# Kernel optimization log

Measured on AMD Instinct MI355X. Metric: run time of the kernel, lower is better.

Reference implementation:

```python
"""One inference step (two trunk layers) of a hybrid decoder: gated parallel branches of
(A) a chunked causal gMLP spatial-gating mixer and (B) a LongNet-style mixture of causal
dilated sliding-window attentions, each branch widened with a SiLU gate path, merged by
per-channel sigmoid gates, adaLN-conditioned pre-RMSNorm residual sub-layers, final RMSNorm.

Inputs
  x_prompt (BATCH, SEQ, D_MODEL), positions 0..SEQ-1
  x_sample (DEC_BATCH, DEC_SEQ, D_MODEL), positions PAST_LEN..PAST_LEN+DEC_SEQ-1
  cache_kv_w128  (DEPTH, DEC_BATCH, min(128, PAST_LEN), 2, HEADS_PER_GROUP, HEAD_DIM)
  cache_kv_w512  (DEPTH, DEC_BATCH, min(512, PAST_LEN), 2, HEADS_PER_GROUP, HEAD_DIM)
  cache_kv_w2048 (DEPTH, DEC_BATCH, min(2048, PAST_LEN), 2, HEADS_PER_GROUP, HEAD_DIM)
      rotated keys [...,0,:,:] and values [...,1,:,:] of the last rows each dilation
      group can still read, in chronological order (row i = position PAST_LEN - n + i)
  c_prompt (BATCH, D_MODEL), c_sample (DEC_BATCH, D_MODEL) conditioning vectors
  weights stacked over DEPTH.
Output tuple
  (y_prompt      (BATCH, SEQ, D_MODEL),
   y_sample      (DEC_BATCH, DEC_SEQ, D_MODEL),
   kv_w128_p     (DEPTH, BATCH, min(128, SEQ), 2, HEADS_PER_GROUP, HEAD_DIM),
   kv_w512_p     (DEPTH, BATCH, min(512, SEQ), 2, HEADS_PER_GROUP, HEAD_DIM),
   kv_w2048_p    (DEPTH, BATCH, min(2048, SEQ), 2, HEADS_PER_GROUP, HEAD_DIM),
   kv_w128_s     (DEPTH, DEC_BATCH, DEC_SEQ, 2, HEADS_PER_GROUP, HEAD_DIM),
   kv_w512_s     (DEPTH, DEC_BATCH, DEC_SEQ, 2, HEADS_PER_GROUP, HEAD_DIM),
   kv_w2048_s    (DEPTH, DEC_BATCH, DEC_SEQ, 2, HEADS_PER_GROUP, HEAD_DIM),
   gm_v_s        (DEPTH, DEC_BATCH, DEC_SEQ, GM_WIDTH))  normalised gMLP v rows of the open chunk
"""
import jax, jax.numpy as jnp
from jax import lax

D_MODEL = 1024
BATCH = 16
SEQ = 2048
DEPTH = 2
DEC_BATCH = 32
DEC_SEQ = 8
PAST_LEN = 16384

GM_WIDTH = 1024
GM_GROUPS = 8
GM_GROUP_CH = GM_WIDTH // GM_GROUPS
CHUNK = 128
HEAD_DIM = 64
HEADS_PER_GROUP = 8
DIL_CONFIGS = ((128, 1), (512, 4), (2048, 16))
N_DIL = 3
ATT_QKV_WIDTH = N_DIL * HEADS_PER_GROUP * HEAD_DIM
ATT_OUT_WIDTH = HEADS_PER_GROUP * HEAD_DIM
BAND = 128
ROPE_THETA = 10000.0
RMS_EPS = 1e-6
LN_EPS = 1e-5
NEG = -1e30


def _proj_sizes():
    return (GM_WIDTH, GM_WIDTH, GM_WIDTH, ATT_QKV_WIDTH, ATT_QKV_WIDTH, ATT_QKV_WIDTH,
            ATT_OUT_WIDTH, D_MODEL, D_MODEL)


def split_projection(proj):
    parts, start = [], 0
    for size in _proj_sizes():
        parts.append(proj[..., start:start + size])
        start += size
    return parts


def rms_norm(x, g):
    xf = x.astype(jnp.float32)
    y = xf * lax.rsqrt(jnp.mean(xf * xf, axis=-1, keepdims=True) + RMS_EPS)
    return (y * g.astype(jnp.float32)).astype(x.dtype)


def layer_norm(x, g, b):
    xf = x.astype(jnp.float32)
    mu = jnp.mean(xf, axis=-1, keepdims=True)
    var = jnp.mean(jnp.square(xf - mu), axis=-1, keepdims=True)
    y = (xf - mu) * lax.rsqrt(var + LN_EPS) * g.astype(jnp.float32) + b.astype(jnp.float32)
    return y.astype(x.dtype)


def rope(x, pos):
    half = HEAD_DIM // 2
    inv_freq = ROPE_THETA ** (-jnp.arange(half, dtype=jnp.float32) / half)
    ang = pos.astype(jnp.float32)[:, None] * inv_freq[None, :]
    ang = ang.reshape(ang.shape[:1] + (1,) * (x.ndim - 3) + (half,))
    cos, sin = jnp.cos(ang), jnp.sin(ang)
    xf = x.astype(jnp.float32)
    x1, x2 = xf[..., :half], xf[..., half:]
    return jnp.concatenate([x1 * cos - x2 * sin, x2 * cos + x1 * sin], axis=-1).astype(x.dtype)


def dilated_band_attention(q, k, v, dil, n_back):
    '''Causal dilated window attention over a full sequence.
    q, k, v: (B, S, H, hd). Query t reads keys t - j*dil, j = 0..n_back (t - j*dil >= 0).
    Positions are regrouped by stride residue (t = i*dil + r) so each residue class is a
    contiguous subsequence with a plain band of n_back; the band is swept in BAND-query blocks
    that read their own and the previous key block. Returns out (B,S,H,hd) f32, lse (B,S,H) f32.'''
    B, S, H, hd = q.shape
    n = S // dil
    nb = -(-n // BAND)
    n_pad = nb * BAND

    def to_sub(a):
        return a.reshape(B, n, dil, H, hd).transpose(0, 2, 1, 3, 4)

    qs = jnp.pad(to_sub(q), ((0, 0), (0, 0), (0, n_pad - n), (0, 0), (0, 0)))
    kv_pad = ((0, 0), (0, 0), (BAND, n_pad - n), (0, 0), (0, 0))
    ks = jnp.pad(to_sub(k), kv_pad)
    vs = jnp.pad(to_sub(v), kv_pad)
    qb = qs.reshape(B, dil, nb, BAND, H, hd)

    def band(a):
        prev = a[:, :, :n_pad].reshape(B, dil, nb, BAND, H, hd)
        cur = a[:, :, BAND:].reshape(B, dil, nb, BAND, H, hd)
        return jnp.concatenate([prev, cur], axis=3)

    kb, vb = band(ks), band(vs)
    s = jnp.einsum('brnqhd,brnkhd->brnhqk', qb, kb,
                   preferred_element_type=jnp.float32) * (HEAD_DIM ** -0.5)
    blk = jnp.arange(nb)[:, None, None]
    qi = jnp.arange(BAND)[None, :, None]
    kj = jnp.arange(2 * BAND)[None, None, :]
    dist = qi + BAND - kj
    key_pos = blk * BAND - BAND + kj
    valid = (dist >= 0) & (dist <= n_back) & (key_pos >= 0)
    s = jnp.where(valid[None, None, :, None], s, NEG)
    lse = jax.nn.logsumexp(s, axis=-1)
    p = jnp.exp(s - lse[..., None])
    o = jnp.einsum('brnhqk,brnkhd->brnqhd', p.astype(vb.dtype), vb,
                   preferred_element_type=jnp.float32)
    o = o.reshape(B, dil, n_pad, H, hd)[:, :, :n].transpose(0, 2, 1, 3, 4).reshape(B, S, H, hd)
    lse = lse.transpose(0, 1, 2, 4, 3).reshape(B, dil, n_pad, H)[:, :, :n]
    lse = lse.transpose(0, 2, 1, 3).reshape(B, S, H)
    return o, lse


def dilated_gather_attention(q, k_all, v_all, dil, n_back):
    '''New queries q (B,T,H,hd) at the last T positions of k_all / v_all (B, n_prev+T, H, hd).
    Keys at distances 0, dil, ..., n_back*dil are gathered by stride.'''
    T = q.shape[1]
    n_prev = k_all.shape[1] - T
    idx = n_prev + jnp.arange(T)[:, None] - dil * jnp.arange(n_back + 1)[None, :]
    valid = idx >= 0
    idx = jnp.maximum(idx, 0)
    kg = jnp.take(k_all, idx, axis=1)
    vg = jnp.take(v_all, idx, axis=1)
    s = jnp.einsum('bthd,btjhd->bhtj', q, kg,
                   preferred_element_type=jnp.float32) * (HEAD_DIM ** -0.5)
    s = jnp.where(valid[None, None], s, NEG)
    lse = jax.nn.logsumexp(s, axis=-1)
    p = jnp.exp(s - lse[..., None])
    o = jnp.einsum('bhtj,btjhd->bthd', p.astype(vg.dtype), vg,
                   preferred_element_type=jnp.float32)
    return o, lse.transpose(0, 2, 1)


def combine_dilations(outs, lses):
    w = jax.nn.softmax(jnp.stack(lses, axis=0), axis=0)
    return jnp.sum(w[..., None] * jnp.stack(outs, axis=0), axis=0)


def gmlp_spatial_prompt(vn, wm, bs):
    B, S, _ = vn.shape
    vc = vn.reshape(B, S // CHUNK, CHUNK, GM_GROUPS, GM_GROUP_CH)
    y = jnp.einsum('gts,bcsgd->bctgd', wm.astype(vn.dtype), vc) + bs.T[:, :, None].astype(vn.dtype)
    return y.reshape(B, S, GM_WIDTH)


def gmlp_spatial_sample(vn, wm, bs):
    B, T, _ = vn.shape
    vc = vn.reshape(B, T, GM_GROUPS, GM_GROUP_CH)
    y = jnp.einsum('gts,bsgd->btgd', wm[:, :T, :T].astype(vn.dtype), vc) + bs.T[:T, :, None].astype(vn.dtype)
    return y.reshape(B, T, GM_WIDTH)


def mixer_layer(x, c, pos, att_core, gm_spatial, w_ada, b_ada, norm_g, w_in,
                gm_ln_g, gm_ln_b, w_gm_out, w_att_out, w_o):
    Bx, S, _ = x.shape
    mod = jnp.dot(jax.nn.silu(c), w_ada) + b_ada
    shift, scale, gate = jnp.split(mod, 3, axis=-1)
    h = rms_norm(x, norm_g) * (1.0 + scale[:, None]) + shift[:, None]
    u, v, z_a, q, k, val, z_b, g_a, g_b = split_projection(jnp.dot(h, w_in))
    vn = layer_norm(jax.nn.gelu(v), gm_ln_g, gm_ln_b)
    y_a = jax.nn.gelu(u) * gm_spatial(vn) * jax.nn.silu(z_a)
    shp = (Bx, S, N_DIL, HEADS_PER_GROUP, HEAD_DIM)
    q = rope(q.reshape(shp), pos)
    k = rope(k.reshape(shp), pos)
    val = val.reshape(shp)
    y_b = att_core(q, k, val).astype(x.dtype).reshape(Bx, S, ATT_OUT_WIDTH) * jax.nn.silu(z_b)
    merged = (jax.nn.sigmoid(g_a) * jnp.dot(y_a, w_gm_out)
              + jax.nn.sigmoid(g_b) * jnp.dot(y_b, w_att_out))
    x = x + gate[:, None] * jnp.dot(merged, w_o)
    return x, k, val, vn


def setup_inputs(seed: int = 0) -> dict:
    key = jax.random.key(seed)
    ks = jax.random.split(key, 24)
    f32 = jnp.float32

    def nrm(k, shape, scale):
        return scale * jax.random.normal(k, shape, f32)

    in_width = sum(_proj_sizes())
    cshape = lambda win: (DEPTH, DEC_BATCH, min(win, PAST_LEN), 2, HEADS_PER_GROUP, HEAD_DIM)
    return {
        'x_prompt': nrm(ks[0], (BATCH, SEQ, D_MODEL), 1.0),
        'x_sample': nrm(ks[1], (DEC_BATCH, DEC_SEQ, D_MODEL), 1.0),
        'cache_kv_w128': nrm(ks[2], cshape(128), 1.0),
        'cache_kv_w512': nrm(ks[3], cshape(512), 1.0),
        'cache_kv_w2048': nrm(ks[4], cshape(2048), 1.0),
        'c_prompt': nrm(ks[5], (BATCH, D_MODEL), 1.0),
        'c_sample': nrm(ks[6], (DEC_BATCH, D_MODEL), 1.0),
        'w_ada': nrm(ks[7], (DEPTH, D_MODEL, 3 * D_MODEL), 0.5 * D_MODEL ** -0.5),
        'b_ada': nrm(ks[8], (DEPTH, 3 * D_MODEL), 0.01),
        'norm_g': 1.0 + nrm(ks[9], (DEPTH, D_MODEL), 0.05),
        'w_in': nrm(ks[10], (DEPTH, D_MODEL, in_width), D_MODEL ** -0.5),
        'gm_ln_g': 1.0 + nrm(ks[11], (DEPTH, GM_WIDTH), 0.05),
        'gm_ln_b': nrm(ks[12], (DEPTH, GM_WIDTH), 0.02),
        'gm_ws': nrm(ks[13], (DEPTH, GM_GROUPS, CHUNK, CHUNK), CHUNK ** -0.5),
        'gm_bs': 1.0 + nrm(ks[14], (DEPTH, GM_GROUPS, CHUNK), 0.1),
        'w_gm_out': nrm(ks[15], (DEPTH, GM_WIDTH, D_MODEL), GM_WIDTH ** -0.5),
        'w_att_out': nrm(ks[16], (DEPTH, ATT_OUT_WIDTH, D_MODEL), ATT_OUT_WIDTH ** -0.5),
        'w_o': nrm(ks[17], (DEPTH, D_MODEL, D_MODEL), D_MODEL ** -0.5),
        'final_g': 1.0 + nrm(ks[18], (D_MODEL,), 0.05),
    }


def reference(x_prompt, x_sample, cache_kv_w128, cache_kv_w512, cache_kv_w2048,
              c_prompt, c_sample, w_ada, b_ada, norm_g, w_in, gm_ln_g, gm_ln_b,
              gm_ws, gm_bs, w_gm_out, w_att_out, w_o, final_g):
    caches = (cache_kv_w128, cache_kv_w512, cache_kv_w2048)
    S = x_prompt.shape[1]
    T = x_sample.shape[1]
    pos_p = jnp.arange(S, dtype=jnp.int32)
    pos_s = PAST_LEN + jnp.arange(T, dtype=jnp.int32)
    causal = jnp.tril(jnp.ones((CHUNK, CHUNK), dtype=bool))
    xp, xs = x_prompt, x_sample
    new_p = [[] for _ in DIL_CONFIGS]
    new_s = [[] for _ in DIL_CONFIGS]
    gm_v_rows = []
    for l in range(DEPTH):
        wm = jnp.where(causal, gm_ws[l], 0.0)
        bs = gm_bs[l]
        lw = (w_ada[l], b_ada[l], norm_g[l], w_in[l], gm_ln_g[l], gm_ln_b[l],
              w_gm_out[l], w_att_out[l], w_o[l])

        def att_prompt(q, k, v):
            outs, lses = [], []
            for g, (win, dil) in enumerate(DIL_CONFIGS):
                o, lse = dilated_band_attention(q[:, :, g], k[:, :, g], v[:, :, g], dil, win // dil)
                outs.append(o)
                lses.append(lse)
            return combine_dilations(outs, lses)

        def att_sample(q, k, v, layer=l):
            outs, lses = [], []
            for g, (win, dil) in enumerate(DIL_CONFIGS):
                buf = caches[g][layer]
                k_all = jnp.concatenate([buf[:, :, 0], k[:, :, g]], axis=1)
                v_all = jnp.concatenate([buf[:, :, 1], v[:, :, g]], axis=1)
                o, lse = dilated_gather_attention(q[:, :, g], k_all, v_all, dil, win // dil)
                outs.append(o)
                lses.append(lse)
            return combine_dilations(outs, lses)

        xp, kp, vp, _ = mixer_layer(xp, c_prompt, pos_p, att_prompt,
                                    lambda vn: gmlp_spatial_prompt(vn, wm, bs), *lw)
        xs, ks_, vs_, vn_s = mixer_layer(xs, c_sample, pos_s, att_sample,
                                         lambda vn: gmlp_spatial_sample(vn, wm, bs), *lw)
        for g, (win, dil) in enumerate(DIL_CONFIGS):
            n_keep = min(win, S)
            new_p[g].append(jnp.stack([kp[:, S - n_keep:, g], vp[:, S - n_keep:, g]], axis=2))
            new_s[g].append(jnp.stack([ks_[:, :, g], vs_[:, :, g]], axis=2))
        gm_v_rows.append(vn_s)

    y_prompt = rms_norm(xp, final_g)
    y_sample = rms_norm(xs, final_g)
    kv_w128_p = jnp.stack(new_p[0])
    kv_w512_p = jnp.stack(new_p[1])
    kv_w2048_p = jnp.stack(new_p[2])
    kv_w128_s = jnp.stack(new_s[0])
    kv_w512_s = jnp.stack(new_s[1])
    kv_w2048_s = jnp.stack(new_s[2])
    gm_v_s = jnp.stack(gm_v_rows)
    return (y_prompt, y_sample, kv_w128_p, kv_w512_p, kv_w2048_p,
            kv_w128_s, kv_w512_s, kv_w2048_s, gm_v_s)
```

## Files before the change

### kernel.hip

```cpp
#include <hip/hip_runtime.h>
#include <hip/hip_cooperative_groups.h>
#include <cstdio>
#include <cstdint>
#include <cmath>
namespace cg = cooperative_groups;

constexpr int D = 1024, SEQ = 2048, NBATCH = 16, MP = NBATCH * SEQ, DBATCH = 32, TDEC = 8, MS = DBATCH * TDEC, MROWS = MP + MS;
constexpr int NPROJ = 10240, NCOND = 48, PAST = 16384;
constexpr int C_U = 0, C_V = 1024, C_ZA = 2048, C_Q = 3072, C_K = 4608, C_VAL = 6144, C_ZB = 7680, C_GA = 8192, C_GB = 9216;
constexpr size_t O_Y = 0, O_KVP0 = (size_t)MROWS * 1024, O_KVP1 = O_KVP0 + 4194304, O_KVP2 = O_KVP1 + 16777216, O_KVS0 = O_KVP2 + 67108864,
                 O_KVS1 = O_KVS0 + 524288, O_KVS2 = O_KVS1 + 524288, O_GMV = O_KVS2 + 524288, O_TOTAL = O_GMV + 524288;

typedef unsigned short bf16;
typedef float f32x4 __attribute__((ext_vector_type(4)));
typedef float f32x2 __attribute__((ext_vector_type(2)));
typedef unsigned u32x4 __attribute__((ext_vector_type(4)));
typedef unsigned u32x2 __attribute__((ext_vector_type(2)));
#define LAS __attribute__((address_space(3)))

__device__ __forceinline__ float sigmoidf_(float z) { return __builtin_amdgcn_rcpf(1.0f + __builtin_amdgcn_exp2f(-1.4426950408889634f * z)); }
__device__ __forceinline__ float siluf_(float z) { return z * sigmoidf_(z); }
__device__ __forceinline__ float geluf_(float x) { return x * sigmoidf_(1.5957691216057308f * (x + 0.044715f * x * x * x)); }
__device__ __forceinline__ unsigned f2bf(float f) { unsigned u = __builtin_bit_cast(unsigned, f); return (u + 0x7fffu + ((u >> 16) & 1u)) >> 16; }
__device__ __forceinline__ unsigned pk2(float lo, float hi) { return f2bf(lo) | (f2bf(hi) << 16); }
__device__ __forceinline__ float bflo(unsigned w) { return __builtin_bit_cast(float, w << 16); }
__device__ __forceinline__ float bfhi(unsigned w) { return __builtin_bit_cast(float, w & 0xffff0000u); }
__device__ __forceinline__ float bf2f(bf16 b) { return __builtin_bit_cast(float, (unsigned)b << 16); }
__device__ __forceinline__ int cond_row(int m) { return m < MP ? (m >> 11) : NBATCH + ((m - MP) >> 3); }

__device__ __forceinline__ float* kv_out_ptr(float* out_, int l, int m, int g, int kvsel) {
    if (m >= MP) { const int r = m - MP; const size_t off = (g == 0 ? O_KVS0 : g == 1 ? O_KVS1 : O_KVS2); return out_ + off + (((size_t)l * MS + r) * 2 + kvsel) * 512; }
    const int b = m >> 11, t = m & 2047; const int nk = g == 0 ? 128 : g == 1 ? 512 : 2048; const int i = t - (SEQ - nk); if (i < 0) return nullptr;
    const size_t off = (g == 0 ? O_KVP0 : g == 1 ? O_KVP1 : O_KVP2); return out_ + off + ((((size_t)l * NBATCH + b) * nk + i) * 2 + kvsel) * 512;
}
constexpr size_t MiB = 1u << 20;
constexpr size_t WS_MOD = 1 * MiB, WS_ROPE = 3 * MiB, WS_WTIN = 4 * MiB, WS_WTGM = 44 * MiB, WS_WTATT = 48 * MiB, WS_WTO = 50 * MiB, WS_WMB = 55 * MiB,
                 WS_H = 56 * MiB, WS_YA = 122 * MiB, WS_YB = 188 * MiB, WS_OG = 222 * MiB, WS_LSE = 320 * MiB, WS_MERGED = 324 * MiB,
                 WS_T = 390 * MiB, WS_X = 520 * MiB,
                 WS_UZ = 650 * MiB, WS_GV = 715 * MiB, WS_Q = 780 * MiB, WS_K = 877 * MiB, WS_V = 974 * MiB, WS_ZB = 1071 * MiB, WS_SGA = 1104 * MiB, WS_SGB = 1169 * MiB, WS_END = 1234 * MiB;
__host__ __device__ __forceinline__ int proj_src_col32(int nb) {
    const int pn = nb >> 3, wb = nb & 7, bj = wb >> 2, q4 = wb & 3;
    if (pn < 8) return (bj ? C_ZA : C_U) + 128 * pn + 32 * q4;
    if (pn < 12) return C_V + 256 * (pn - 8) + 32 * wb;
    if (pn < 18) return C_Q + (4 * (pn - 12) + q4) * 64 + 32 * bj;
    if (pn < 24) return C_K + (4 * (pn - 18) + q4) * 64 + 32 * bj;
    if (pn < 30) return C_VAL + 256 * (pn - 24) + 32 * wb;
    if (pn < 32) return C_ZB + 256 * (pn - 30) + 32 * wb;
    if (pn < 36) return C_GA + 256 * (pn - 32) + 32 * wb;
    return C_GB + 256 * (pn - 36) + 32 * wb;
}

namespace pg8 {
#define PG8_LAS __attribute__((address_space(3)))
typedef unsigned short bf16_t;
typedef short bf16x8 __attribute__((ext_vector_type(8)));
typedef float f32x4 __attribute__((ext_vector_type(4)));
typedef unsigned u32x4 __attribute__((ext_vector_type(4)));
constexpr int BM = 256, BK = 64, HALF = 128, HTB = HALF * BK * 2  , STAGE_BYTES = 8 * HTB, NXCD = 8, WGM = 8;

__host__ __device__ __forceinline__ int lds_byte(int r, int c) { const int st = (r >> 4) * 2 + (c >> 5), rr = r & 15, cc = c & 31, ob = rr * 64 + cc * 2; return st * 1024 + (ob ^ (((ob >> 9) & 1) << 5)); }
__host__ __device__ __forceinline__ void stage_rc(int b, int& R, int& C) { const int st = b / 1024, sb = b % 1024, swz = sb ^ (((sb >> 9) & 1) << 5); R = (st >> 1) * 16 + swz / 64; C = (st & 1) * 32 + (swz % 64) / 2; }
__host__ __device__ __forceinline__ int perm32(int rho) { const int n = rho >> 4, i = rho & 15; return 8 * (i >> 2) + 4 * n + (i & 3); }

struct Unit { int pm, pn; };
struct Gemm { const bf16_t* A; const bf16_t* Bt; int M, N, K; };

struct StaticOrder {
    int nM, nN, nwg, G, c;
    __host__ __device__ void init(int M, int N, int G_, int c_) { nM = M / BM; nN = N / BM; nwg = nM * nN; G = G_; c = c_; }
    __host__ __device__ bool next(int i, Unit& u) const {
        const long L = (long)i * G + c; if (L >= nwg) return false;
        int wgid = (int)L; { const int q = nwg / NXCD, r = nwg % NXCD, xcd = wgid % NXCD, off = wgid / NXCD; wgid = (xcd < r ? xcd * (q + 1) : r * (q + 1) + (xcd - r) * q) + off; }
        const int nig = WGM * nN, gid = wgid / nig, fm = gid * WGM, gsz = (nM - fm) < WGM ? (nM - fm) : WGM;
        u.pm = fm + ((wgid % nig) % gsz); u.pn = (wgid % nig) / gsz; return true;
    }
    __device__ __forceinline__ void a_ready(const Unit&) const {}
    __device__ __forceinline__ void done(const Unit&) const {}
};

__device__ __forceinline__ unsigned cvt_pk_bf16(float lo, float hi) { unsigned r; asm volatile("v_cvt_pk_bf16_f32 %0, %1, %2" : "=v"(r) : "v"(lo), "v"(hi)); return r; }
typedef float f32x2 __attribute__((ext_vector_type(2)));
__device__ __forceinline__ u32x4 pack8(const f32x4 a, const f32x4 b) { u32x4 w; w.x = cvt_pk_bf16(a[0], a[1]); w.y = cvt_pk_bf16(a[2], a[3]); w.z = cvt_pk_bf16(b[0], b[1]); w.w = cvt_pk_bf16(b[2], b[3]); return w; }
struct EpiProj {
    static constexpr bool PERM = true, AFTER_DRAIN = false;
    unsigned char* ws; float* out; int l;
    __device__ __forceinline__ void operator()(const f32x4 (&acc)[2][2][4][2], const Unit& u, int wr, int wc, int fr, int fq) const {
        const int pn = u.pn, row0 = u.pm * BM + wr * 64 + fr;
        if (pn < 8) {
            bf16_t* O = (bf16_t*)(ws + ::WS_UZ) + 128 * pn + 32 * wc + 8 * fq;
#pragma unroll
            for (int ai = 0; ai < 2; ++ai)
#pragma unroll
                for (int m = 0; m < 4; ++m) { f32x4 r0, r1;
#pragma unroll
                    for (int j = 0; j < 4; ++j) { r0[j] = ::geluf_(acc[ai][0][m][0][j]) * ::siluf_(acc[ai][1][m][0][j]); r1[j] = ::geluf_(acc[ai][0][m][1][j]) * ::siluf_(acc[ai][1][m][1][j]); }
                    *(u32x4*)(O + (size_t)(row0 + ai * HALF + m * 16) * 1024) = pack8(r0, r1); }
        } else if (pn < 12 || pn >= 30) {
            const int kind = pn < 12 ? 0 : pn < 32 ? 1 : 2;
            bf16_t* O; int ld;
            if (pn < 12) { O = (bf16_t*)(ws + ::WS_GV) + 256 * (pn - 8); ld = 1024; } else if (pn < 32) { O = (bf16_t*)(ws + ::WS_ZB) + 256 * (pn - 30); ld = 512; }
            else if (pn < 36) { O = (bf16_t*)(ws + ::WS_SGA) + 256 * (pn - 32); ld = 1024; } else { O = (bf16_t*)(ws + ::WS_SGB) + 256 * (pn - 36); ld = 1024; }
            O += 32 * wc + 8 * fq;
#pragma unroll
            for (int ai = 0; ai < 2; ++ai)
#pragma unroll
                for (int m = 0; m < 4; ++m)
#pragma unroll
                    for (int bj = 0; bj < 2; ++bj) { f32x4 r0, r1;
#pragma unroll
                        for (int j = 0; j < 4; ++j) { const float x0 = acc[ai][bj][m][0][j], x1 = acc[ai][bj][m][1][j];
                            r0[j] = kind == 0 ? ::geluf_(x0) : kind == 1 ? ::siluf_(x0) : ::sigmoidf_(x0); r1[j] = kind == 0 ? ::geluf_(x1) : kind == 1 ? ::siluf_(x1) : ::sigmoidf_(x1); }
                        *(u32x4*)(O + (size_t)(row0 + ai * HALF + m * 16) * ld + bj * HALF) = pack8(r0, r1); }
        } else if (pn < 24) {
            const bool isk = pn >= 18; const int head = 4 * (isk ? pn - 18 : pn - 12) + wc;
            bf16_t* O = (bf16_t*)(ws + (isk ? ::WS_K : ::WS_Q)) + head * 64 + 8 * fq;
            const f32x2* rt = (const f32x2*)(ws + ::WS_ROPE);
#pragma unroll
            for (int ai = 0; ai < 2; ++ai)
#pragma unroll
                for (int m = 0; m < 4; ++m) { const int row = row0 + ai * HALF + m * 16; const int pi = row < ::MP ? (row & 2047) : ::SEQ + ((row - ::MP) & 7);
                    const f32x4* cp = (const f32x4*)(rt + pi * 32 + 8 * fq); const f32x4 cs0 = cp[0], cs1 = cp[1], cs2 = cp[2], cs3 = cp[3];
                    const f32x4 xa = acc[ai][0][m][0], xb = acc[ai][0][m][1], ya = acc[ai][1][m][0], yb = acc[ai][1][m][1];
                    f32x4 o1a, o1b, o2a, o2b;
                    o1a[0] = xa[0] * cs0[0] - ya[0] * cs0[1]; o2a[0] = ya[0] * cs0[0] + xa[0] * cs0[1]; o1a[1] = xa[1] * cs0[2] - ya[1] * cs0[3]; o2a[1] = ya[1] * cs0[2] + xa[1] * cs0[3];
                    o1a[2] = xa[2] * cs1[0] - ya[2] * cs1[1]; o2a[2] = ya[2] * cs1[0] + xa[2] * cs1[1]; o1a[3] = xa[3] * cs1[2] - ya[3] * cs1[3]; o2a[3] = ya[3] * cs1[2] + xa[3] * cs1[3];
                    o1b[0] = xb[0] * cs2[0] - yb[0] * cs2[1]; o2b[0] = yb[0] * cs2[0] + xb[0] * cs2[1]; o1b[1] = xb[1] * cs2[2] - yb[1] * cs2[3]; o2b[1] = yb[1] * cs2[2] + xb[1] * cs2[3];
                    o1b[2] = xb[2] * cs3[0] - yb[2] * cs3[1]; o2b[2] = yb[2] * cs3[0] + xb[2] * cs3[1]; o1b[3] = xb[3] * cs3[2] - yb[3] * cs3[3]; o2b[3] = yb[3] * cs3[2] + xb[3] * cs3[3];
                    bf16_t* op = O + (size_t)row * 1536; *(u32x4*)op = pack8(o1a, o1b); *(u32x4*)(op + 32) = pack8(o2a, o2b);
                    if (isk) { float* ko = ::kv_out_ptr(out, l, row, head >> 3, 0); if (ko) { ko += (head & 7) * 64 + 8 * fq; *(f32x4*)ko = o1a; *(f32x4*)(ko + 4) = o1b; *(f32x4*)(ko + 32) = o2a; *(f32x4*)(ko + 36) = o2b; } } }
        } else {
            bf16_t* O = (bf16_t*)(ws + ::WS_V) + 256 * (pn - 24) + 32 * wc + 8 * fq;
#pragma unroll
            for (int ai = 0; ai < 2; ++ai)
#pragma unroll
                for (int m = 0; m < 4; ++m) { const int row = row0 + ai * HALF + m * 16;
#pragma unroll
                    for (int bj = 0; bj < 2; ++bj) { const int col = 256 * (pn - 24) + bj * HALF + 32 * wc + 8 * fq;
                        *(u32x4*)(O + (size_t)row * 1536 + bj * HALF) = pack8(acc[ai][bj][m][0], acc[ai][bj][m][1]);
                        float* vo = ::kv_out_ptr(out, l, row, col >> 9, 1); if (vo) { vo += col & 511; *(f32x4*)vo = acc[ai][bj][m][0]; *(f32x4*)(vo + 4) = acc[ai][bj][m][1]; } } }
        }
    }
};
struct EpiGate1 {
    static constexpr bool PERM = false, AFTER_DRAIN = false;
    float* Tq; const bf16_t* G; int ldg;
    __device__ __forceinline__ void operator()(const f32x4 (&acc)[2][2][4][2], const Unit& u, int wr, int wc, int fr, int fq) const {
        const int row0 = u.pm * BM + wr * 64 + fr, col0 = u.pn * BM + wc * 32 + 4 * fq;
#pragma unroll
        for (int ai = 0; ai < 2; ++ai)
#pragma unroll
            for (int m = 0; m < 4; ++m) { const size_t r = (size_t)(row0 + ai * HALF + m * 16);
#pragma unroll
                for (int bj = 0; bj < 2; ++bj)
#pragma unroll
                    for (int n = 0; n < 2; ++n) { const int c = col0 + bj * HALF + n * 16; const u32x2 gw = *(const u32x2*)(G + r * ldg + c);
                        f32x4 o; o[0] = ::bflo(gw.x) * acc[ai][bj][m][n][0]; o[1] = ::bfhi(gw.x) * acc[ai][bj][m][n][1];
                        o[2] = ::bflo(gw.y) * acc[ai][bj][m][n][2]; o[3] = ::bfhi(gw.y) * acc[ai][bj][m][n][3];
                        *(f32x4*)(Tq + r * 1024 + c) = o; } }
    }
};
struct EpiGate2 {
    static constexpr bool PERM = false, AFTER_DRAIN = false;
    const float* Tq; const bf16_t* G; int ldg; bf16_t* O;
    __device__ __forceinline__ void operator()(const f32x4 (&acc)[2][2][4][2], const Unit& u, int wr, int wc, int fr, int fq) const {
        const int row0 = u.pm * BM + wr * 64 + fr, col0 = u.pn * BM + wc * 32 + 4 * fq;
#pragma unroll
        for (int ai = 0; ai < 2; ++ai)
#pragma unroll
            for (int m = 0; m < 4; ++m) { const size_t r = (size_t)(row0 + ai * HALF + m * 16);
#pragma unroll
                for (int bj = 0; bj < 2; ++bj)
#pragma unroll
                    for (int n = 0; n < 2; ++n) { const int c = col0 + bj * HALF + n * 16; const u32x2 gw = *(const u32x2*)(G + r * ldg + c); const f32x4 t = *(const f32x4*)(Tq + r * 1024 + c);
                        const float o0 = t[0] + ::bflo(gw.x) * acc[ai][bj][m][n][0], o1 = t[1] + ::bfhi(gw.x) * acc[ai][bj][m][n][1];
                        const float o2 = t[2] + ::bflo(gw.y) * acc[ai][bj][m][n][2], o3 = t[3] + ::bfhi(gw.y) * acc[ai][bj][m][n][3];
                        u32x2 w; w.x = cvt_pk_bf16(o0, o1); w.y = cvt_pk_bf16(o2, o3); *(u32x2*)(O + r * 1024 + c) = w; } }
    }
};
struct EpiResid {
    static constexpr bool PERM = false, AFTER_DRAIN = false;
    const float* xp; const float* xs; const float* gate  ; float* xo;
    __device__ __forceinline__ void operator()(const f32x4 (&acc)[2][2][4][2], const Unit& u, int wr, int wc, int fr, int fq) const {
        const int row0 = u.pm * BM + wr * 64 + fr, col0 = u.pn * BM + wc * 32 + 4 * fq;
#pragma unroll
        for (int ai = 0; ai < 2; ++ai)
#pragma unroll
            for (int m = 0; m < 4; ++m) { const int r = row0 + ai * HALF + m * 16; const float* xr = r < ::MP ? xp + (size_t)r * 1024 : xs + (size_t)(r - ::MP) * 1024;
                const float* gr = gate + (size_t)::cond_row(r) * 3072;
#pragma unroll
                for (int bj = 0; bj < 2; ++bj)
#pragma unroll
                    for (int n = 0; n < 2; ++n) { const int c = col0 + bj * HALF + n * 16; const f32x4 xv = *(const f32x4*)(xr + c), gv = *(const f32x4*)(gr + c);
                        *(f32x4*)(xo + (size_t)r * 1024 + c) = xv + gv * acc[ai][bj][m][n]; } }
    }
};
template <class Epi, class Sched, bool ALIGN_EPI = false, bool SP2 = false>
__device__ __forceinline__ void gemm_phase(PG8_LAS unsigned char* lds, const Gemm g, const Sched& S, const Epi& E) {
    int tid_ = threadIdx.x; asm volatile("" : "+v"(tid_));
    const int tid = tid_, wid = __builtin_amdgcn_readfirstlane(tid >> 6), lane = tid & 63, wr = wid >> 2, wc = wid & 3, fr = lane & 15, fq = lane >> 4;
    const int K = g.K, nt = K / BK;
    unsigned voffA[2], voffB[2];
#pragma unroll
    for (int i = 0; i < 2; ++i) { int R, C; stage_rc(tid * 16 + i * 8192, R, C); const int Rb = Epi::PERM ? ((R & ~31) + perm32(R & 31)) : R;
        voffA[i] = (unsigned)(R * K + C) * 2u; voffB[i] = (unsigned)(Rb * K + C) * 2u; }
    const size_t kstep = (size_t)(BK * 2);
    const size_t hstep = (size_t)HALF * K * 2;
    const size_t tstep = 2 * hstep;
    const unsigned ldsw = (unsigned)wid * 1024u;
    const int aoff = lds_byte(wr * 64 + fr, fq * 8), boff = lds_byte(wc * 32 + fr, fq * 8);
#define PG8_SA(b, h) (((b) * 2 + (h)) * HTB)
#define PG8_SB(b, h) ((4 + (b) * 2 + (h)) * HTB)
#define PG8_STAGE(bufoff, gbase, voff) do { _Pragma("unroll") for (int _i = 0; _i < 2; ++_i) \
        __builtin_amdgcn_global_load_lds((const unsigned*)((const char*)(gbase) + (voff)[_i]), (PG8_LAS unsigned*)(lds + (bufoff) + ldsw + _i * 8192), 16, 0, 0); } while (0)
#define PG8_LDA(dst, b, h) do { _Pragma("unroll") for (int m = 0; m < 4; ++m) _Pragma("unroll") for (int k = 0; k < 2; ++k) dst[m][k] = *(const PG8_LAS bf16x8*)(lds + PG8_SA(b, h) + aoff + m * 2048 + k * 1024); } while (0)
#define PG8_LDB(dst, b, h) do { _Pragma("unroll") for (int n = 0; n < 2; ++n) _Pragma("unroll") for (int k = 0; k < 2; ++k) dst[n][k] = *(const PG8_LAS bf16x8*)(lds + PG8_SB(b, h) + boff + n * 2048 + k * 1024); } while (0)
#define PG8_MMA(ai, bj, At, Bt) do { __builtin_amdgcn_s_setprio(1); _Pragma("unroll") for (int m = 0; m < 4; ++m) _Pragma("unroll") for (int n = 0; n < 2; ++n) _Pragma("unroll") for (int k = 0; k < 2; ++k) \
        acc[ai][bj][m][n] = __builtin_amdgcn_mfma_f32_16x16x32_bf16(Bt[n][k], At[m][k], acc[ai][bj][m][n], 0, 0, 0); __builtin_amdgcn_s_setprio(0); } while (0)
#define PG8_WAIT_V(n) asm volatile("s_waitcnt vmcnt(" #n ")" ::: "memory")
#define PG8_WAIT_L(n) asm volatile("s_waitcnt lgkmcnt(" #n ")" ::: "memory")
#define PG8_BAR __builtin_amdgcn_s_barrier()
#define PG8_SCHED __builtin_amdgcn_sched_barrier(0)
    Unit cur, nxt; int ui = 0;
    if (!S.next(0, cur)) return;
    f32x4 acc[2][2][4][2];
#pragma unroll
    for (int a = 0; a < 2; ++a)
#pragma unroll
        for (int b = 0; b < 2; ++b)
#pragma unroll
            for (int m = 0; m < 4; ++m)
#pragma unroll
                for (int n = 0; n < 2; ++n) acc[a][b][m][n] = (f32x4){0.f, 0.f, 0.f, 0.f};
    bf16x8 At[4][2], B0[2][2], B1[2][2];
    const char* cA = (const char*)g.A + (size_t)cur.pm * tstep; const char* cB = (const char*)g.Bt + (size_t)cur.pn * tstep;
    S.a_ready(cur);
    if constexpr (SP2) {
        PG8_STAGE(PG8_SB(0, 0), cB, voffB); PG8_STAGE(PG8_SB(0, 1), cB + hstep, voffB); PG8_STAGE(PG8_SA(0, 0), cA, voffA); PG8_STAGE(PG8_SA(0, 1), cA + hstep, voffA);
        if (wr == 1) PG8_BAR;
        PG8_WAIT_V(2); PG8_BAR;
        PG8_STAGE(PG8_SB(1, 0), cB + kstep, voffB); PG8_STAGE(PG8_SA(1, 0), cA + kstep, voffA); PG8_STAGE(PG8_SB(1, 1), cB + hstep + kstep, voffB);
        PG8_WAIT_V(6); PG8_BAR;
    } else {
        PG8_STAGE(PG8_SB(0, 0), cB, voffB); PG8_STAGE(PG8_SA(0, 0), cA, voffA); PG8_STAGE(PG8_SB(0, 1), cB + hstep, voffB); PG8_STAGE(PG8_SA(0, 1), cA + hstep, voffA);
        if (wr == 1) PG8_BAR;
        PG8_WAIT_V(4); PG8_BAR;
        PG8_STAGE(PG8_SB(1, 0), cB + kstep, voffB); PG8_STAGE(PG8_SA(1, 0), cA + kstep, voffA); PG8_STAGE(PG8_SB(1, 1), cB + hstep + kstep, voffB);
        PG8_WAIT_V(6); PG8_BAR;
    }
    for (;;) {
        const bool has_next = S.next(ui + 1, nxt);
        const char* nA = has_next ? (const char*)g.A + (size_t)nxt.pm * tstep : cA; const char* nB = has_next ? (const char*)g.Bt + (size_t)nxt.pn * tstep : cB;
        for (int t = 0; t < nt; t += 2) {
            const bool last = (t == nt - 2);
            const char* a1 = cA + (size_t)(t + 1) * kstep;
            const char* a2 = last ? nA : cA + (size_t)(t + 2) * kstep; const char* b2 = last ? nB : cB + (size_t)(t + 2) * kstep;
            const char* a3 = a2 + kstep; const char* b3 = b2 + kstep;
            if (last && has_next) S.a_ready(nxt);
            if constexpr (SP2) {
            PG8_LDB(B0, 0, 0); PG8_LDB(B1, 0, 1); PG8_SCHED; PG8_LDA(At, 0, 0); PG8_STAGE(PG8_SA(1, 1), a1 + hstep, voffA);
            PG8_WAIT_V(8); PG8_WAIT_L(0); PG8_BAR; PG8_MMA(0, 0, At, B0); PG8_MMA(0, 1, At, B1); PG8_BAR; PG8_SCHED;
            PG8_LDA(At, 0, 1); PG8_STAGE(PG8_SB(0, 0), b2, voffB); PG8_STAGE(PG8_SB(0, 1), b2 + hstep, voffB); PG8_STAGE(PG8_SA(0, 0), a2, voffA);
            PG8_WAIT_V(8); PG8_WAIT_L(0); PG8_BAR; PG8_MMA(1, 0, At, B0); PG8_MMA(1, 1, At, B1); PG8_BAR; PG8_SCHED;
            PG8_LDB(B0, 1, 0); PG8_LDB(B1, 1, 1); PG8_SCHED; PG8_LDA(At, 1, 0); PG8_STAGE(PG8_SA(0, 1), a2 + hstep, voffA);
            PG8_WAIT_V(8); PG8_WAIT_L(0); PG8_BAR; PG8_MMA(0, 0, At, B0); PG8_MMA(0, 1, At, B1); PG8_BAR; PG8_SCHED;
            PG8_LDA(At, 1, 1); PG8_STAGE(PG8_SB(1, 0), b3, voffB); PG8_STAGE(PG8_SB(1, 1), b3 + hstep, voffB); PG8_STAGE(PG8_SA(1, 0), a3, voffA);
            PG8_WAIT_V(8); PG8_WAIT_L(0); PG8_BAR; PG8_MMA(1, 0, At, B0); PG8_MMA(1, 1, At, B1); PG8_BAR; PG8_SCHED;
            } else {
            PG8_LDB(B0, 0, 0); PG8_SCHED; PG8_LDA(At, 0, 0); PG8_STAGE(PG8_SA(1, 1), a1 + hstep, voffA);
            PG8_WAIT_L(8); PG8_BAR; PG8_WAIT_L(0); PG8_MMA(0, 0, At, B0); PG8_BAR; PG8_SCHED;
            PG8_LDB(B1, 0, 1); PG8_STAGE(PG8_SB(0, 0), b2, voffB);
            PG8_BAR; PG8_WAIT_L(0); PG8_MMA(0, 1, At, B1); PG8_BAR;
            PG8_LDA(At, 0, 1); PG8_STAGE(PG8_SA(0, 0), a2, voffA);
            PG8_BAR; PG8_WAIT_L(0); PG8_MMA(1, 0, At, B0); PG8_BAR; PG8_SCHED;
            PG8_STAGE(PG8_SB(0, 1), b2 + hstep, voffB);
            PG8_WAIT_V(6); PG8_BAR; PG8_MMA(1, 1, At, B1); PG8_BAR;
            PG8_LDB(B0, 1, 0); PG8_SCHED; PG8_LDA(At, 1, 0); PG8_STAGE(PG8_SA(0, 1), a2 + hstep, voffA);
            PG8_WAIT_L(8); PG8_BAR; PG8_WAIT_L(0); PG8_MMA(0, 0, At, B0); PG8_BAR; PG8_SCHED;
            PG8_LDB(B1, 1, 1); PG8_STAGE(PG8_SB(1, 0), b3, voffB);
            PG8_BAR; PG8_WAIT_L(0); PG8_MMA(0, 1, At, B1); PG8_BAR;
            PG8_LDA(At, 1, 1); PG8_STAGE(PG8_SA(1, 0), a3, voffA);
            PG8_BAR; PG8_WAIT_L(0); PG8_MMA(1, 0, At, B0); PG8_BAR; PG8_SCHED;
            PG8_STAGE(PG8_SB(1, 1), b3 + hstep, voffB);
            PG8_WAIT_V(6); PG8_BAR; PG8_MMA(1, 1, At, B1); PG8_BAR;
            }
        }
        if constexpr (ALIGN_EPI) { if (wr == 0) PG8_BAR; }
        if constexpr (!Epi::AFTER_DRAIN) { E(acc, cur, wr, wc, fr, fq); S.done(cur); }
        if (!has_next) break;
#pragma unroll
        for (int a = 0; a < 2; ++a)
#pragma unroll
            for (int b = 0; b < 2; ++b)
#pragma unroll
                for (int m = 0; m < 4; ++m)
#pragma unroll
                    for (int n = 0; n < 2; ++n) acc[a][b][m][n] = (f32x4){0.f, 0.f, 0.f, 0.f};
        cur = nxt; cA = nA; cB = nB; ++ui;
        if constexpr (ALIGN_EPI) { if (wr == 1) PG8_BAR; }
    }
    PG8_WAIT_V(0);
    if constexpr (!ALIGN_EPI) { if (wr == 0) PG8_BAR; }
    PG8_BAR;
    if constexpr (Epi::AFTER_DRAIN) { E.fused(acc, cur, wr, wc, fr, fq, lds, wid, lane); S.done(cur); }
#undef PG8_SA
#undef PG8_SB
#undef PG8_STAGE
#undef PG8_LDA
#undef PG8_LDB
#undef PG8_MMA
#undef PG8_WAIT_V
#undef PG8_WAIT_L
#undef PG8_BAR
#undef PG8_SCHED
}
}

constexpr size_t OG_STRIDE = (size_t)MROWS * 512;
constexpr size_t LSE_STRIDE = (size_t)MROWS * 8;
constexpr int LDS_BYTES = 147456;
constexpr int NTHREADS = 512;

struct Args {
    const float* x_prompt; const float* x_sample; const float* cache0; const float* cache1; const float* cache2; const float* c_prompt; const float* c_sample;
    const float* w_ada; const float* b_ada; const float* norm_g; const float* w_in; const float* gm_ln_g; const float* gm_ln_b; const float* gm_ws; const float* gm_bs;
    const float* w_gm_out; const float* w_att_out; const float* w_o; const float* final_g;
    float* out; unsigned char* ws;
};
constexpr int PTAB_OFF = 131072 + 1024;
struct PT {
    LAS const unsigned long long* t;
    __device__ __forceinline__ unsigned long long g(int i) const { const unsigned long long v = t[i]; const unsigned lo = __builtin_amdgcn_readfirstlane((unsigned)v), hi = __builtin_amdgcn_readfirstlane((unsigned)(v >> 32)); return ((unsigned long long)hi << 32) | lo; }
#define GASP(v) ((__attribute__((address_space(1))) unsigned char*)(v))
#define PTF(name, idx) __device__ __forceinline__ const float* name() const { return (const float*)GASP(g(idx)); }
    PTF(x_prompt, 0) PTF(x_sample, 1) PTF(cache0, 2) PTF(cache1, 3) PTF(cache2, 4) PTF(c_prompt, 5) PTF(c_sample, 6) PTF(w_ada, 7) PTF(b_ada, 8) PTF(norm_g, 9) PTF(w_in, 10)
    PTF(gm_ln_g, 11) PTF(gm_ln_b, 12) PTF(gm_ws, 13) PTF(gm_bs, 14) PTF(w_gm_out, 15) PTF(w_att_out, 16) PTF(w_o, 17) PTF(final_g, 18)
#undef PTF
    __device__ __forceinline__ float* out() const { return (float*)GASP(g(19)); }
    __device__ __forceinline__ unsigned char* ws() const { return (unsigned char*)GASP(g(20)); }
};
__device__ const float INV_FREQ[32] = {1.000000000e+00f, 7.498942614e-01f, 5.623413324e-01f, 4.216965139e-01f, 3.162277639e-01f, 2.371373773e-01f, 1.778279394e-01f, 1.333521307e-01f, 1.000000015e-01f, 7.498941571e-02f, 5.623413250e-02f, 4.216965288e-02f, 3.162277490e-02f, 2.371373773e-02f, 1.778279431e-02f, 1.333521493e-02f, 9.999999776e-03f, 7.498941850e-03f, 5.623413250e-03f, 4.216964822e-03f, 3.162277630e-03f, 2.371373586e-03f, 1.778279431e-03f, 1.333521446e-03f, 1.000000047e-03f, 7.498942432e-04f, 5.623413017e-04f, 4.216965172e-04f, 3.162277571e-04f, 2.371373703e-04f, 1.778279402e-04f, 1.333521504e-04f};

__device__ __forceinline__ float wave_sum(float v) {
#pragma unroll
    for (int o = 1; o < 64; o <<= 1) v += __shfl_xor(v, o);
    return v;
}

template <bool PROJ_ORDER> __device__ __forceinline__ void p0_transpose_item(const float* W, int K, int N, bf16* WT, LAS float* scr, int item, int lane) {
    const int nblk = N / 32, kb = item / nblk, nb = item % nblk, k0 = 64 * kb, n0 = 32 * nb, ns = PROJ_ORDER ? proj_src_col32(nb) : n0;
#pragma unroll 8
    for (int i = 0; i < 32; ++i) { const int kk = 2 * i + (lane >> 5); scr[kk * 33 + (lane & 31)] = W[(size_t)(k0 + kk) * N + ns + (lane & 31)]; }
    asm volatile("s_waitcnt lgkmcnt(0)" ::: "memory");
    const int c = lane & 7;
#pragma unroll
    for (int j = 0; j < 4; ++j) { const int n = (lane >> 3) + 8 * j; const LAS float* s = scr + (8 * c) * 33 + n;
        u32x4 o; o.x = pk2(s[0 * 33], s[1 * 33]); o.y = pk2(s[2 * 33], s[3 * 33]); o.z = pk2(s[4 * 33], s[5 * 33]); o.w = pk2(s[6 * 33], s[7 * 33]);
        *(u32x4*)(WT + (size_t)(n0 + n) * K + k0 + 8 * c) = o; }
    asm volatile("s_waitcnt lgkmcnt(0)" ::: "memory");
}

__device__ __forceinline__ void p0_mod_item(const PT& a, LAS unsigned char* lds, int item, int tid) {
    const float* c_prompt_ = a.c_prompt(); const float* c_sample_ = a.c_sample(); const float* w_ada_ = a.w_ada(); const float* b_ada_ = a.b_ada(); unsigned char* ws_ = a.ws();
    const int wave = tid >> 6, lane = tid & 63;
    const int rg = item % 3; const int r2 = item / 3; const int cb = r2 % 48; const int l = r2 / 48;
    const int row0 = rg * 16, col = cb * 64 + lane, k0 = wave * 128;
    LAS float* tab = (LAS float*)(lds + wave * 8192);
    for (int e = lane; e < 2048; e += 64) { const int rr = e >> 7, kk = e & 127; const int cr = row0 + rr;
        const float* cp = cr < NBATCH ? c_prompt_ + (size_t)cr * 1024 : c_sample_ + (size_t)(cr - NBATCH) * 1024; tab[e] = siluf_(cp[k0 + kk]); }
    asm volatile("s_waitcnt lgkmcnt(0)" ::: "memory");
    float acc[16];
#pragma unroll
    for (int r = 0; r < 16; ++r) acc[r] = 0.f;
    const float* wp = w_ada_ + (size_t)l * 1024 * 3072 + (size_t)k0 * 3072 + col;
#pragma unroll 2
    for (int kk = 0; kk < 128; kk += 4) {
        const float w0 = wp[(size_t)(kk + 0) * 3072], w1 = wp[(size_t)(kk + 1) * 3072], w2 = wp[(size_t)(kk + 2) * 3072], w3 = wp[(size_t)(kk + 3) * 3072];
#pragma unroll
        for (int r = 0; r < 16; ++r) { const f32x4 t = *(const LAS f32x4*)(tab + r * 128 + kk); acc[r] += (t[0] * w0 + t[1] * w1) + (t[2] * w2 + t[3] * w3); }
    }
    LAS float* red = (LAS float*)(lds + 65536);
#pragma unroll
    for (int r = 0; r < 16; ++r) red[(wave * 16 + r) * 64 + lane] = acc[r];
    __syncthreads();
    float* mod = (float*)(ws_ + WS_MOD);
    for (int e = tid; e < 1024; e += NTHREADS) { const int rr = e >> 6, cc = e & 63; float s = 0.f;
#pragma unroll
        for (int w = 0; w < 8; ++w) s += red[(w * 16 + rr) * 64 + cc];
        const int colg = cb * 64 + cc; mod[((size_t)l * NCOND + row0 + rr) * 3072 + colg] = s + b_ada_[l * 3072 + colg]; }
    __syncthreads();
}

__device__ __forceinline__ void p0_phase(const PT& a, LAS unsigned char* lds, int tid, int bid, int G) {
    const float* w_in_ = a.w_in(); const float* w_gm_out_ = a.w_gm_out(); const float* w_att_out_ = a.w_att_out(); const float* w_o_ = a.w_o(); unsigned char* ws_ = a.ws();
    const int wave = tid >> 6, lane = tid & 63;
    for (int it = bid; it < 288; it += G) p0_mod_item(a, lds, it, tid);
    { f32x2* rt = (f32x2*)(ws_ + WS_ROPE);
      for (int e = bid * NTHREADS + tid; e < 2056 * 32; e += G * NTHREADS) { const int pi = e >> 5, i = e & 31; const int pos = pi < SEQ ? pi : PAST + (pi - SEQ);
          const float ang = (float)pos * INV_FREQ[i]; const double rv = (double)ang * 0.15915494309189535; const float f = (float)(rv - rint(rv));
          f32x2 cs; cs.x = __builtin_amdgcn_cosf(f); cs.y = __builtin_amdgcn_sinf(f); rt[e] = cs; } }
    { const float* gm_ws_ = a.gm_ws(); bf16* wmb = (bf16*)(ws_ + WS_WMB);
      for (int e = bid * NTHREADS + tid; e < 2 * 8 * 16384; e += G * NTHREADS) { const int sidx = e & 127, tt = (e >> 7) & 127; wmb[e] = sidx <= tt ? (bf16)f2bf(gm_ws_[e]) : (bf16)0; } }
    LAS float* scr = (LAS float*)(lds + wave * 16384);
    const int gw = bid * 8 + wave, NGW = G * 8;
    constexpr int I_IN = 16 * 320, I_GM = 16 * 32, I_ATT = 8 * 32, I_O = 16 * 32, I_L = I_IN + I_GM + I_ATT + I_O;
    for (int it = gw; it < 2 * I_L; it += NGW) {
        const int l = it / I_L; int r = it % I_L;
        if (r < I_IN) { p0_transpose_item<true>(w_in_ + (size_t)l * 1024 * NPROJ, 1024, NPROJ, (bf16*)(ws_ + WS_WTIN) + (size_t)l * NPROJ * 1024, scr, r, lane); continue; } r -= I_IN;
        if (r < I_GM) { p0_transpose_item<false>(w_gm_out_ + (size_t)l * 1024 * 1024, 1024, 1024, (bf16*)(ws_ + WS_WTGM) + (size_t)l * 1024 * 1024, scr, r, lane); continue; } r -= I_GM;
        if (r < I_ATT) { p0_transpose_item<false>(w_att_out_ + (size_t)l * 512 * 1024, 512, 1024, (bf16*)(ws_ + WS_WTATT) + (size_t)l * 1024 * 512, scr, r, lane); continue; } r -= I_ATT;
        p0_transpose_item<false>(w_o_ + (size_t)l * 1024 * 1024, 1024, 1024, (bf16*)(ws_ + WS_WTO) + (size_t)l * 1024 * 1024, scr, r, lane);
    }
}

__device__ __forceinline__ void norm_phase(const PT& a, int l  , const float* xbuf  , int tid, int bid, int G) {
    const float* x_prompt_ = a.x_prompt(); const float* x_sample_ = a.x_sample(); const float* norm_g_ = a.norm_g(); const float* final_g_ = a.final_g(); float* out_ = a.out(); unsigned char* ws_ = a.ws();
    const int wave = tid >> 6, lane = tid & 63; const int gw = bid * 8 + wave, NGW = G * 8;
    const float* mod = (const float*)(ws_ + WS_MOD);
    bf16* H = (bf16*)(ws_ + WS_H);
    for (int m = gw; m < MROWS; m += NGW) {
        const float* xr = xbuf ? xbuf + (size_t)m * 1024 : (m < MP ? x_prompt_ + (size_t)m * 1024 : x_sample_ + (size_t)(m - MP) * 1024);
        f32x4 v[4]; float ss = 0.f;
#pragma unroll
        for (int j = 0; j < 4; ++j) { v[j] = *(const f32x4*)(xr + 4 * lane + 256 * j); ss += (v[j][0] * v[j][0] + v[j][1] * v[j][1]) + (v[j][2] * v[j][2] + v[j][3] * v[j][3]); }
        const float rstd = 1.0f / sqrtf(wave_sum(ss) * (1.0f / 1024.0f) + 1e-6f);
        if (l < 2) {
            const float* mr = mod + ((size_t)l * NCOND + cond_row(m)) * 3072;
#pragma unroll
            for (int j = 0; j < 4; ++j) { const int c = 4 * lane + 256 * j; const f32x4 g = *(const f32x4*)(norm_g_ + l * 1024 + c), sh = *(const f32x4*)(mr + c), sc = *(const f32x4*)(mr + 1024 + c);
                const f32x4 h = (v[j] * rstd) * g * (sc + 1.0f) + sh; u32x2 w; w.x = pk2(h[0], h[1]); w.y = pk2(h[2], h[3]); *(u32x2*)(H + (size_t)m * 1024 + c) = w; }
        } else {
#pragma unroll
            for (int j = 0; j < 4; ++j) { const int c = 4 * lane + 256 * j; const f32x4 g = *(const f32x4*)(final_g_ + c); *(f32x4*)(out_ + O_Y + (size_t)m * 1024 + c) = (v[j] * rstd) * g; }
        }
    }
}

typedef short bf16x8_t __attribute__((ext_vector_type(8)));
typedef float f32x16 __attribute__((ext_vector_type(16)));
typedef short s16x4_t __attribute__((ext_vector_type(4)));
__device__ __forceinline__ s16x4_t vtr(LAS const unsigned char* p) { return __builtin_bit_cast(s16x4_t, __builtin_amdgcn_ds_read_tr16_b64_v4i16((LAS s16x4_t*)p)); }
__device__ __forceinline__ void spatial_item(const PT& a, int l, int ci, LAS unsigned char* lds, int tid) {
    unsigned char* ws_ = a.ws(); const float* lng_ = a.gm_ln_g() + l * 1024; const float* lnb_ = a.gm_ln_b() + l * 1024; const float* bs_ = a.gm_bs() + (size_t)l * 1024; float* out_ = a.out();
    const int wave = __builtin_amdgcn_readfirstlane(tid >> 6), lane = tid & 63;
    const int m0 = ci < 256 ? ci * 128 : MP + (ci - 256) * 8, nrows = ci < 256 ? 128 : 8;
    const bf16* GV = (const bf16*)(ws_ + WS_GV); const bf16* UZ = (const bf16*)(ws_ + WS_UZ); bf16* YA = (bf16*)(ws_ + WS_YA);
    LAS f32x2* stat = (LAS f32x2*)(lds + 131072);
    { const int nper = nrows >> 3;
      for (int rr = 0; rr < nper; ++rr) { const int row = wave * nper + rr; const bf16* pr = GV + (size_t)(m0 + row) * 1024;
          float gv[16]; float sm = 0.f;
#pragma unroll
          for (int j = 0; j < 2; ++j) { const u32x4 w = *(const u32x4*)(pr + 8 * lane + 512 * j);
              gv[8 * j + 0] = bflo(w.x); gv[8 * j + 1] = bfhi(w.x); gv[8 * j + 2] = bflo(w.y); gv[8 * j + 3] = bfhi(w.y);
              gv[8 * j + 4] = bflo(w.z); gv[8 * j + 5] = bfhi(w.z); gv[8 * j + 6] = bflo(w.w); gv[8 * j + 7] = bfhi(w.w); }
#pragma unroll
          for (int i = 0; i < 16; ++i) sm += gv[i];
          const float mu = wave_sum(sm) * (1.0f / 1024.0f); float q = 0.f;
#pragma unroll
          for (int i = 0; i < 16; ++i) { const float dlt = gv[i] - mu; q += dlt * dlt; }
          const float rstd = 1.0f / sqrtf(wave_sum(q) * (1.0f / 1024.0f) + 1e-5f);
          if (lane == 0) stat[row] = (f32x2){mu, rstd};
          if (nrows == 8) {
#pragma unroll
              for (int j = 0; j < 2; ++j) { const int c = 8 * lane + 512 * j; float o[8];
#pragma unroll
                  for (int i = 0; i < 8; ++i) o[i] = (gv[8 * j + i] - mu) * rstd * lng_[c + i] + lnb_[c + i];
                  float* go = out_ + O_GMV + ((size_t)l * MS + (m0 - MP + row)) * 1024 + c; *(f32x4*)go = (f32x4){o[0], o[1], o[2], o[3]}; *(f32x4*)(go + 4) = (f32x4){o[4], o[5], o[6], o[7]}; } }
      } }
    __syncthreads();
    { const int g = wave, t32 = lane & 31, hi = lane >> 5; LAS unsigned char* img = lds + wave * 16384;
      const bf16* wmb = (const bf16*)(ws_ + WS_WMB) + ((size_t)l * 8 + g) * 16384;
      for (int hf = 0; hf < 2; ++hf) { const int col0 = g * 128 + hf * 64, c = lane & 7;
          float lg[8], lb[8];
#pragma unroll
          for (int i = 0; i < 8; ++i) { lg[i] = lng_[col0 + 8 * c + i]; lb[i] = lnb_[col0 + 8 * c + i]; }
#pragma unroll 4
          for (int i = 0; i < 16; ++i) { const int row = 8 * i + (lane >> 3); u32x4 w = (u32x4){0u, 0u, 0u, 0u};
              if (row < nrows) { const u32x4 x = *(const u32x4*)(GV + (size_t)(m0 + row) * 1024 + col0 + 8 * c); const f32x2 st = stat[row];
                  w.x = pk2((bflo(x.x) - st.x) * st.y * lg[0] + lb[0], (bfhi(x.x) - st.x) * st.y * lg[1] + lb[1]);
                  w.y = pk2((bflo(x.y) - st.x) * st.y * lg[2] + lb[2], (bfhi(x.y) - st.x) * st.y * lg[3] + lb[3]);
                  w.z = pk2((bflo(x.z) - st.x) * st.y * lg[4] + lb[4], (bfhi(x.z) - st.x) * st.y * lg[5] + lb[5]);
                  w.w = pk2((bflo(x.w) - st.x) * st.y * lg[6] + lb[6], (bfhi(x.w) - st.x) * st.y * lg[7] + lb[7]); }
              *(LAS u32x4*)(img + (c >> 2) * 8192 + row * 64 + (c & 3) * 16) = w; }
          const int gidx = lane >> 4, qp = (lane & 15) >> 2, pp = lane & 3;
          LAS const unsigned char* rp = img + (8 * (gidx >> 1) + qp) * 64 + (16 * (gidx & 1) + 4 * pp) * 2;
          const int ntt = nrows == 128 ? 4 : 1;
#pragma unroll
          for (int tt = 0; tt < 4; ++tt) { if (tt < ntt) {
              bf16x8_t bfr[8];
#pragma unroll
              for (int ks = 0; ks < 2 * tt + 2; ++ks) bfr[ks] = *(const bf16x8_t*)(wmb + (size_t)(32 * tt + t32) * 128 + 16 * ks + 8 * hi);
              const int t = 32 * tt + t32; const float bsv = bs_[g * 128 + (t < 128 ? t : 0)];
#pragma unroll
              for (int dhh = 0; dhh < 2; ++dhh) { f32x16 acc;
#pragma unroll
                  for (int j = 0; j < 16; ++j) acc[j] = 0.f;
#pragma unroll
                  for (int ks = 0; ks < 2 * tt + 2; ++ks) { const s16x4_t lo = vtr(rp + dhh * 8192 + ks * 1024), hi4 = vtr(rp + dhh * 8192 + ks * 1024 + 256);
                      const bf16x8_t af = (bf16x8_t){lo[0], lo[1], lo[2], lo[3], hi4[0], hi4[1], hi4[2], hi4[3]};
                      acc = __builtin_amdgcn_mfma_f32_32x32x16_bf16(af, bfr[ks], acc, 0, 0, 0); }
                  if (t < nrows) { const size_t m = (size_t)(m0 + t);
#pragma unroll
                      for (int j4 = 0; j4 < 4; ++j4) { const int dcol = col0 + dhh * 32 + 8 * j4 + 4 * hi;
                          const u32x2 uw = *(const u32x2*)(UZ + m * 1024 + dcol);
                          u32x2 o; o.x = pk2(bflo(uw.x) * (acc[4 * j4 + 0] + bsv), bfhi(uw.x) * (acc[4 * j4 + 1] + bsv)); o.y = pk2(bflo(uw.y) * (acc[4 * j4 + 2] + bsv), bfhi(uw.y) * (acc[4 * j4 + 3] + bsv));
                          *(u32x2*)(YA + m * 1024 + dcol) = o; } }
              } } }
      } }
    __syncthreads();
}
__device__ __forceinline__ void spatial_phase(const PT& a, int l, LAS unsigned char* lds, int tid, int bid, int G) {
    for (int it = bid; it < 256 + DBATCH; it += G) spatial_item(a, l, it, lds, tid);
}

__device__ __forceinline__ int crow(int j, int hi) { return (j & 3) + 8 * (j >> 2) + 4 * hi; }
__device__ __forceinline__ unsigned cvtpk(float lo, float hi) { unsigned r; asm volatile("v_cvt_pk_bf16_f32 %0, %1, %2" : "=v"(r) : "v"(lo), "v"(hi)); return r; }
constexpr float ATT_SCALE2 = 0.125f * 1.4426950408889634f;

template <int NT> __device__ __forceinline__ void attn_unit(const bf16* Qb, const bf16* Kb, const bf16* Vb, int pitch, int dil, int r, int qt, bf16* Og, float* Lg, LAS unsigned char* vst, int lane) {
    const int q32 = lane & 31, hi = lane >> 5;
    const size_t qtok = (size_t)((32 * qt + q32) * dil + r);
    bf16x8_t qf[4];
#pragma unroll
    for (int ks = 0; ks < 4; ++ks) qf[ks] = *(const bf16x8_t*)(Qb + qtok * pitch + 16 * ks + 8 * hi);
    f32x16 st[NT];
#pragma unroll
    for (int ti = 0; ti < NT; ++ti) { const int kt = qt - (NT - 1) + ti;
        const bf16* kp = Kb + (size_t)((32 * kt + q32) * dil + r) * pitch + 8 * hi;
        const bf16x8_t k0 = *(const bf16x8_t*)kp, k1 = *(const bf16x8_t*)(kp + 16), k2 = *(const bf16x8_t*)(kp + 32), k3 = *(const bf16x8_t*)(kp + 48);
        f32x16 acc;
#pragma unroll
        for (int j = 0; j < 16; ++j) acc[j] = 0.f;
        acc = __builtin_amdgcn_mfma_f32_32x32x16_bf16(k0, qf[0], acc, 0, 0, 0); acc = __builtin_amdgcn_mfma_f32_32x32x16_bf16(k1, qf[1], acc, 0, 0, 0);
        acc = __builtin_amdgcn_mfma_f32_32x32x16_bf16(k2, qf[2], acc, 0, 0, 0); acc = __builtin_amdgcn_mfma_f32_32x32x16_bf16(k3, qf[3], acc, 0, 0, 0);
#pragma unroll
        for (int j = 0; j < 16; ++j) { const int cr = crow(j, hi); bool valid = true;
            if (NT == 5 && ti == 0) valid = cr >= q32;
            if (ti == NT - 1) valid = valid && (cr <= q32);
            st[ti][j] = valid ? acc[j] * ATT_SCALE2 : -1e30f; }
    }
    float mx = -1e30f;
#pragma unroll
    for (int ti = 0; ti < NT; ++ti)
#pragma unroll
        for (int j = 0; j < 16; ++j) mx = fmaxf(mx, st[ti][j]);
    mx = fmaxf(mx, __shfl_xor(mx, 32));
    float lsum = 0.f;
#pragma unroll
    for (int ti = 0; ti < NT; ++ti)
#pragma unroll
        for (int j = 0; j < 16; ++j) { st[ti][j] = __builtin_amdgcn_exp2f(st[ti][j] - mx); lsum += st[ti][j]; }
    lsum += __shfl_xor(lsum, 32);
    f32x16 o[2];
#pragma unroll
    for (int j = 0; j < 16; ++j) { o[0][j] = 0.f; o[1][j] = 0.f; }
#pragma unroll
    for (int ti = 0; ti < NT; ++ti) { const int kt = qt - (NT - 1) + ti; LAS unsigned char* img = vst + (ti & 1) * 4096;
#pragma unroll
        for (int jj = 0; jj < 4; ++jj) { const int key = 8 * jj + (lane >> 3), c = lane & 7;
            const u32x4 vv = *(const u32x4*)(Vb + (size_t)((32 * kt + key) * dil + r) * pitch + 8 * c);
            *(LAS u32x4*)(img + (c >> 2) * 2048 + key * 64 + (c & 3) * 16) = vv; }
#pragma unroll
        for (int ks2 = 0; ks2 < 2; ++ks2) {
            u32x4 pw; pw.x = cvtpk(st[ti][8 * ks2 + 0], st[ti][8 * ks2 + 1]); pw.y = cvtpk(st[ti][8 * ks2 + 2], st[ti][8 * ks2 + 3]); pw.z = cvtpk(st[ti][8 * ks2 + 4], st[ti][8 * ks2 + 5]); pw.w = cvtpk(st[ti][8 * ks2 + 6], st[ti][8 * ks2 + 7]);
            const bf16x8_t pf = __builtin_bit_cast(bf16x8_t, pw);
            const int gidx = lane >> 4, qp = (lane & 15) >> 2, pp = lane & 3;
            LAS const unsigned char* rp = img + (16 * ks2 + 4 * (gidx >> 1) + qp) * 64 + (16 * (gidx & 1) + 4 * pp) * 2;
#pragma unroll
            for (int dh = 0; dh < 2; ++dh) { const s16x4_t lo = vtr(rp + dh * 2048), hi4 = vtr(rp + dh * 2048 + 8 * 64);
                const bf16x8_t vf = (bf16x8_t){lo[0], lo[1], lo[2], lo[3], hi4[0], hi4[1], hi4[2], hi4[3]};
                o[dh] = __builtin_amdgcn_mfma_f32_32x32x16_bf16(vf, pf, o[dh], 0, 0, 0); }
        }
    }
    const float inv = 1.0f / lsum; bf16* op = Og + qtok * 512;
#pragma unroll
    for (int dh = 0; dh < 2; ++dh)
#pragma unroll
        for (int j4 = 0; j4 < 4; ++j4) { u32x2 w; w.x = cvtpk(o[dh][4 * j4 + 0] * inv, o[dh][4 * j4 + 1] * inv); w.y = cvtpk(o[dh][4 * j4 + 2] * inv, o[dh][4 * j4 + 3] * inv);
            *(u32x2*)(op + 32 * dh + 8 * j4 + 4 * hi) = w; }
    if (hi == 0) Lg[qtok * 8] = (mx + __builtin_amdgcn_logf(lsum)) * 0.6931471805599453f;
}

__device__ __forceinline__ void attn_prompt_item(const PT& a, int item, LAS unsigned char* lds, int tid) {
    unsigned char* ws_ = a.ws();
    const int wave = __builtin_amdgcn_readfirstlane(tid >> 6), lane = tid & 63; const int c = item & 3, h = (item >> 2) & 7, b = item >> 5;
    const size_t qoff = (size_t)b * SEQ * 1536 + h * 64; bf16* OG = (bf16*)(ws_ + WS_OG) + (size_t)b * SEQ * 512 + h * 64; float* LSE = (float*)(ws_ + WS_LSE) + (size_t)b * SEQ * 8 + h;
    LAS unsigned char* vst = lds + wave * 8192;
    for (int i = 0; i < 6; ++i) { const int u = wave + 8 * i, g = u >> 4, j = u & 15;
        int dil, r, qt; if (g == 0) { dil = 1; r = 0; qt = 16 * c + j; } else if (g == 1) { dil = 4; r = j >> 2; qt = 4 * c + (j & 3); } else { dil = 16; r = j; qt = c; }
        const bf16* Qb = (const bf16*)(ws_ + WS_Q) + qoff + g * 512; const bf16* Kb = (const bf16*)(ws_ + WS_K) + qoff + g * 512; const bf16* Vb = (const bf16*)(ws_ + WS_V) + qoff + g * 512;
        bf16* Og = OG + (size_t)g * OG_STRIDE; float* Lg = LSE + (size_t)g * LSE_STRIDE;
        const int nt = qt >= 4 ? 5 : qt + 1;
        switch (nt) {
            case 1: attn_unit<1>(Qb, Kb, Vb, 1536, dil, r, qt, Og, Lg, vst, lane); break;
            case 2: attn_unit<2>(Qb, Kb, Vb, 1536, dil, r, qt, Og, Lg, vst, lane); break;
            case 3: attn_unit<3>(Qb, Kb, Vb, 1536, dil, r, qt, Og, Lg, vst, lane); break;
            case 4: attn_unit<4>(Qb, Kb, Vb, 1536, dil, r, qt, Og, Lg, vst, lane); break;
            default: attn_unit<5>(Qb, Kb, Vb, 1536, dil, r, qt, Og, Lg, vst, lane); break;
        }
    }
    __syncthreads();
    { const size_t t = (size_t)(512 * c + tid); const float l0 = LSE[t * 8], l1 = LSE[LSE_STRIDE + t * 8], l2 = LSE[2 * LSE_STRIDE + t * 8];
      const float mx = fmaxf(l0, fmaxf(l1, l2)); float w0 = __expf(l0 - mx), w1 = __expf(l1 - mx), w2 = __expf(l2 - mx); const float inv = 1.0f / (w0 + w1 + w2); w0 *= inv; w1 *= inv; w2 *= inv;
      const bf16* zp = (const bf16*)(ws_ + WS_ZB) + ((size_t)b * SEQ + t) * 512 + h * 64; bf16* yp = (bf16*)(ws_ + WS_YB) + ((size_t)b * SEQ + t) * 512 + h * 64;
#pragma unroll 2
      for (int k8 = 0; k8 < 8; ++k8) {
          const u32x4 a0 = *(const u32x4*)(OG + t * 512 + 8 * k8), a1 = *(const u32x4*)(OG + OG_STRIDE + t * 512 + 8 * k8), a2 = *(const u32x4*)(OG + 2 * OG_STRIDE + t * 512 + 8 * k8), zb = *(const u32x4*)(zp + 8 * k8);
          u32x4 o;
          o.x = pk2((w0 * bflo(a0.x) + w1 * bflo(a1.x) + w2 * bflo(a2.x)) * bflo(zb.x), (w0 * bfhi(a0.x) + w1 * bfhi(a1.x) + w2 * bfhi(a2.x)) * bfhi(zb.x));
          o.y = pk2((w0 * bflo(a0.y) + w1 * bflo(a1.y) + w2 * bflo(a2.y)) * bflo(zb.y), (w0 * bfhi(a0.y) + w1 * bfhi(a1.y) + w2 * bfhi(a2.y)) * bfhi(zb.y));
          o.z = pk2((w0 * bflo(a0.z) + w1 * bflo(a1.z) + w2 * bflo(a2.z)) * bflo(zb.z), (w0 * bfhi(a0.z) + w1 * bfhi(a1.z) + w2 * bfhi(a2.z)) * bfhi(zb.z));
          o.w = pk2((w0 * bflo(a0.w) + w1 * bflo(a1.w) + w2 * bflo(a2.w)) * bflo(zb.w), (w0 * bfhi(a0.w) + w1 * bfhi(a1.w) + w2 * bfhi(a2.w)) * bfhi(zb.w));
          *(u32x4*)(yp + 8 * k8) = o; }
    }
}

__device__ __forceinline__ void attn_sample_item(const PT& a, int l, int item, LAS unsigned char* lds, int tid) {
    unsigned char* ws_ = a.ws(); const float* cache0_ = a.cache0(); const float* cache1_ = a.cache1(); const float* cache2_ = a.cache2();
    const int wave = __builtin_amdgcn_readfirstlane(tid >> 6), lane = tid & 63; const int b = item >> 3, t = item & 7; const int h = lane >> 3, ds = (lane & 7) * 8;
    const bf16* QA = (const bf16*)(ws_ + WS_Q); const bf16* KA = (const bf16*)(ws_ + WS_K); const bf16* VA = (const bf16*)(ws_ + WS_V); const size_t m = (size_t)MP + item;
    LAS float* PO = (LAS float*)(lds + 65536); LAS float* PM = (LAS float*)(lds + 65536 + 49152); LAS float* PL = PM + 192;
    for (int g = 0; g < 3; ++g) { const int dil = g == 0 ? 1 : g == 1 ? 4 : 16, nprev = 128 * dil;
        const float* cache = (g == 0 ? cache0_ : g == 1 ? cache1_ : cache2_) + ((size_t)l * DBATCH + b) * nprev * 1024;
        float q[8]; { const u32x4 w = *(const u32x4*)(QA + m * 1536 + g * 512 + h * 64 + ds);
            q[0] = bflo(w.x) * ATT_SCALE2; q[1] = bfhi(w.x) * ATT_SCALE2; q[2] = bflo(w.y) * ATT_SCALE2; q[3] = bfhi(w.y) * ATT_SCALE2; q[4] = bflo(w.z) * ATT_SCALE2; q[5] = bfhi(w.z) * ATT_SCALE2; q[6] = bflo(w.w) * ATT_SCALE2; q[7] = bfhi(w.w) * ATT_SCALE2; }
        float o[8];
#pragma unroll
        for (int i = 0; i < 8; ++i) o[i] = 0.f;
        float mx = -1e30f, lsum = 0.f;
        const int j0 = wave == 0 ? 0 : 16 * wave + 1, j1 = 16 * wave + 16;
        for (int jb = j0; jb <= j1; jb += 8) {
            float kf[8][8], vf[8][8];
#pragma unroll
            for (int u = 0; u < 8; ++u) { const int j = jb + u <= j1 ? jb + u : j1; const int idx = nprev + t - dil * j;
                if (idx >= nprev) { const size_t ko = ((size_t)MP + b * 8 + (idx - nprev)) * 1536 + g * 512 + h * 64 + ds; const u32x4 kw = *(const u32x4*)(KA + ko), vw = *(const u32x4*)(VA + ko);
                    kf[u][0] = bflo(kw.x); kf[u][1] = bfhi(kw.x); kf[u][2] = bflo(kw.y); kf[u][3] = bfhi(kw.y); kf[u][4] = bflo(kw.z); kf[u][5] = bfhi(kw.z); kf[u][6] = bflo(kw.w); kf[u][7] = bfhi(kw.w);
                    vf[u][0] = bflo(vw.x); vf[u][1] = bfhi(vw.x); vf[u][2] = bflo(vw.y); vf[u][3] = bfhi(vw.y); vf[u][4] = bflo(vw.z); vf[u][5] = bfhi(vw.z); vf[u][6] = bflo(vw.w); vf[u][7] = bfhi(vw.w);
                } else { const float* kp = cache + (size_t)idx * 1024 + h * 64 + ds; const f32x4 k0 = *(const f32x4*)kp, k1 = *(const f32x4*)(kp + 4), v0 = *(const f32x4*)(kp + 512), v1 = *(const f32x4*)(kp + 516);
                    kf[u][0] = k0[0]; kf[u][1] = k0[1]; kf[u][2] = k0[2]; kf[u][3] = k0[3]; kf[u][4] = k1[0]; kf[u][5] = k1[1]; kf[u][6] = k1[2]; kf[u][7] = k1[3];
                    vf[u][0] = v0[0]; vf[u][1] = v0[1]; vf[u][2] = v0[2]; vf[u][3] = v0[3]; vf[u][4] = v1[0]; vf[u][5] = v1[1]; vf[u][6] = v1[2]; vf[u][7] = v1[3]; } }
#pragma unroll
            for (int u = 0; u < 8; ++u) { if (jb + u <= j1) {
                float s = 0.f;
#pragma unroll
                for (int i = 0; i < 8; ++i) s += q[i] * kf[u][i];
                s += __shfl_xor(s, 1); s += __shfl_xor(s, 2); s += __shfl_xor(s, 4);
                const float mn = fmaxf(mx, s), corr = __builtin_amdgcn_exp2f(mx - mn), p = __builtin_amdgcn_exp2f(s - mn); mx = mn; lsum = lsum * corr + p;
#pragma unroll
                for (int i = 0; i < 8; ++i) o[i] = o[i] * corr + p * vf[u][i]; } }
        }
        const int pi = g * 8 + wave;
        *(LAS f32x4*)(PO + pi * 512 + lane * 8) = (f32x4){o[0], o[1], o[2], o[3]}; *(LAS f32x4*)(PO + pi * 512 + lane * 8 + 4) = (f32x4){o[4], o[5], o[6], o[7]};
        if ((lane & 7) == 0) { PM[pi * 8 + h] = mx; PL[pi * 8 + h] = lsum; }
    }
    __syncthreads();
    { const int hh = tid >> 6; float M = -1e30f;
#pragma unroll
      for (int p = 0; p < 24; ++p) M = fmaxf(M, PM[p * 8 + hh]);
      float L = 0.f, acc = 0.f;
#pragma unroll
      for (int p = 0; p < 24; ++p) { const float w = __builtin_amdgcn_exp2f(PM[p * 8 + hh] - M); L += w * PL[p * 8 + hh]; acc += w * PO[p * 512 + tid]; }
      const float zb = bf2f(((const bf16*)(ws_ + WS_ZB))[m * 512 + tid]);
      ((bf16*)(ws_ + WS_YB))[m * 512 + tid] = (bf16)f2bf(acc / L * zb); }
    __syncthreads();
}

__device__ __forceinline__ void attn_phase(const PT& a, int l, LAS unsigned char* lds, int tid, int bid, int G) {
    for (int it = bid; it < MS; it += G) attn_sample_item(a, l, it, lds, tid);
    for (int it = bid; it < NBATCH * 8 * 4; it += G) attn_prompt_item(a, it, lds, tid);
}


__global__ void __launch_bounds__(NTHREADS, 2) hybrid_step_fwd(Args ka) {
    extern __shared__ __attribute__((aligned(16))) unsigned char lds_raw[];
    LAS unsigned char* lds = (LAS unsigned char*)lds_raw;
    cg::grid_group grid = cg::this_grid();
    const int bid = blockIdx.x, G = gridDim.x;
    { LAS unsigned long long* pt = (LAS unsigned long long*)(lds + PTAB_OFF);
      if (threadIdx.x == 0) { pt[0] = (unsigned long long)ka.x_prompt; pt[1] = (unsigned long long)ka.x_sample; pt[2] = (unsigned long long)ka.cache0; pt[3] = (unsigned long long)ka.cache1; pt[4] = (unsigned long long)ka.cache2;
          pt[5] = (unsigned long long)ka.c_prompt; pt[6] = (unsigned long long)ka.c_sample; pt[7] = (unsigned long long)ka.w_ada; pt[8] = (unsigned long long)ka.b_ada; pt[9] = (unsigned long long)ka.norm_g;
          pt[10] = (unsigned long long)ka.w_in; pt[11] = (unsigned long long)ka.gm_ln_g; pt[12] = (unsigned long long)ka.gm_ln_b; pt[13] = (unsigned long long)ka.gm_ws; pt[14] = (unsigned long long)ka.gm_bs;
          pt[15] = (unsigned long long)ka.w_gm_out; pt[16] = (unsigned long long)ka.w_att_out; pt[17] = (unsigned long long)ka.w_o; pt[18] = (unsigned long long)ka.final_g; pt[19] = (unsigned long long)ka.out; pt[20] = (unsigned long long)ka.ws; }
      __syncthreads(); }
    PT a; a.t = (LAS const unsigned long long*)(lds + PTAB_OFF);
#define TID() ({ int t_ = threadIdx.x; asm volatile("" : "+v"(t_)); t_; })
#define WSP(T, off) ((T*)(a.ws() + (off)))

    p0_phase(a, lds, TID(), bid, G);
    grid.sync();
    norm_phase(a, 0, nullptr, TID(), bid, G);
    grid.sync();
    for (int l = 0; l < 2; ++l) {
        { pg8::Gemm g{WSP(bf16, WS_H), WSP(bf16, WS_WTIN) + (size_t)l * NPROJ * 1024, MROWS, NPROJ, 1024}; pg8::StaticOrder S; S.init(MROWS, NPROJ, G, bid);
          pg8::EpiProj E{a.ws(), a.out(), l}; pg8::gemm_phase<pg8::EpiProj, pg8::StaticOrder, true, true>(lds, g, S, E); }
        grid.sync();
        spatial_phase(a, l, lds, TID(), bid, G);
        attn_phase(a, l, lds, TID(), bid, G);
        grid.sync();
        { pg8::Gemm g{WSP(bf16, WS_YA), WSP(bf16, WS_WTGM) + (size_t)l * 1024 * 1024, MROWS, 1024, 1024}; pg8::StaticOrder S; S.init(MROWS, 1024, G, bid);
          pg8::EpiGate1 E{WSP(float, WS_T), WSP(bf16, WS_SGA), 1024}; pg8::gemm_phase<pg8::EpiGate1, pg8::StaticOrder, true, true>(lds, g, S, E); }
        { pg8::Gemm g{WSP(bf16, WS_YB), WSP(bf16, WS_WTATT) + (size_t)l * 1024 * 512, MROWS, 1024, 512}; pg8::StaticOrder S; S.init(MROWS, 1024, G, bid);
          pg8::EpiGate2 E{WSP(float, WS_T), WSP(bf16, WS_SGB), 1024, WSP(bf16, WS_MERGED)}; pg8::gemm_phase<pg8::EpiGate2, pg8::StaticOrder, true, true>(lds, g, S, E); }
        grid.sync();
        { pg8::Gemm g{WSP(bf16, WS_MERGED), WSP(bf16, WS_WTO) + (size_t)l * 1024 * 1024, MROWS, 1024, 1024}; pg8::StaticOrder S; S.init(MROWS, 1024, G, bid);
          float* XB = WSP(float, WS_X);
          pg8::EpiResid E{l == 0 ? a.x_prompt() : XB, l == 0 ? a.x_sample() : XB + (size_t)MP * 1024, WSP(float, WS_MOD) + (size_t)l * NCOND * 3072 + 2048, XB};
          pg8::gemm_phase<pg8::EpiResid, pg8::StaticOrder, true, true>(lds, g, S, E); }
        grid.sync();
        norm_phase(a, l + 1, WSP(float, WS_X), TID(), bid, G);
        if (l == 0) grid.sync();
    }
}

extern "C" void kernel_launch(void* const* d_in, const int* in_sizes, int n_in, void* d_out, int out_size, void* d_ws, size_t ws_size, hipStream_t stream) {
    static int grid = 0;
    if (grid == 0) {
        if (n_in != 19 || (size_t)out_size != O_TOTAL || ws_size < WS_END) { fprintf(stderr, "kernel_launch: unexpected sizes: n_in %d out %d (want %zu) ws %zu (want >= %zu)\n", n_in, out_size, (size_t)O_TOTAL, ws_size, (size_t)WS_END); grid = -1; return; }
        int dev = 0, cus = 0, per_cu = 0;
        hipGetDevice(&dev); hipDeviceGetAttribute(&cus, hipDeviceAttributeMultiprocessorCount, dev);
        if (hipFuncSetAttribute((const void*)hybrid_step_fwd, hipFuncAttributeMaxDynamicSharedMemorySize, LDS_BYTES) != hipSuccess) { fprintf(stderr, "kernel_launch: hipFuncSetAttribute failed\n"); grid = -1; return; }
        if (hipOccupancyMaxActiveBlocksPerMultiprocessor(&per_cu, (const void*)hybrid_step_fwd, NTHREADS, LDS_BYTES) != hipSuccess || per_cu < 1) { fprintf(stderr, "kernel_launch: occupancy query failed (%d)\n", per_cu); (void)hipGetLastError(); grid = -1; return; }
        grid = cus * per_cu;
        fprintf(stderr, "kernel_launch: %d CUs x %d blocks/CU -> grid %d\n", cus, per_cu, grid);
    }
    if (grid < 0) return;
    Args a{};
    a.x_prompt = (const float*)d_in[0]; a.x_sample = (const float*)d_in[1]; a.cache0 = (const float*)d_in[2]; a.cache1 = (const float*)d_in[3]; a.cache2 = (const float*)d_in[4];
    a.c_prompt = (const float*)d_in[5]; a.c_sample = (const float*)d_in[6]; a.w_ada = (const float*)d_in[7]; a.b_ada = (const float*)d_in[8]; a.norm_g = (const float*)d_in[9];
    a.w_in = (const float*)d_in[10]; a.gm_ln_g = (const float*)d_in[11]; a.gm_ln_b = (const float*)d_in[12]; a.gm_ws = (const float*)d_in[13]; a.gm_bs = (const float*)d_in[14];
    a.w_gm_out = (const float*)d_in[15]; a.w_att_out = (const float*)d_in[16]; a.w_o = (const float*)d_in[17]; a.final_g = (const float*)d_in[18];
    a.out = (float*)d_out; a.ws = (unsigned char*)d_ws;
    void* args[] = {&a};
    hipError_t e = hipLaunchCooperativeKernel((const void*)hybrid_step_fwd, dim3(grid), dim3(NTHREADS), args, LDS_BYTES, stream);
    if (e != hipSuccess) fprintf(stderr, "kernel_launch: cooperative launch failed: %s (grid %d)\n", hipGetErrorString(e), grid);
}
```

Baseline: 3.597 ms.

## Fuse gate GEMMs into one K-concat GEMM, permute QKV layout, XCD-aware barrier

Concatenates the gMLP and attention output weights along K into one 1536-wide transposed matrix and writes both branch outputs into one shared Y buffer. A single GEMM then produces the merged output: a mid-K hook rescales the partial accumulator by SGA/SGB and the epilogue multiplies by SGB. This removes the fp32 T round trip and a second GEMM pass. It also adds a per-dilation permuted Q/K/V layout so attention can read contiguous rows from LDS, and replaces grid.sync with a hierarchical per-XCD atomic barrier that needs a memset of the workspace head each launch. Risks: the division trick assumes SGB is nonzero, the layout changes touch many phases, and the spin barrier has timeout fallbacks. PROBE_DUP repeat macros are included but are off by default.

```diff
diff --git a/kernel.hip b/kernel.hip
--- a/kernel.hip
+++ b/kernel.hip
@@ -33,10 +33,15 @@
     const int b = m >> 11, t = m & 2047; const int nk = g == 0 ? 128 : g == 1 ? 512 : 2048; const int i = t - (SEQ - nk); if (i < 0) return nullptr;
     const size_t off = (g == 0 ? O_KVP0 : g == 1 ? O_KVP1 : O_KVP2); return out_ + off + ((((size_t)l * NBATCH + b) * nk + i) * 2 + kvsel) * 512;
 }
+constexpr size_t QKV_S_OFF = (size_t)NBATCH * 24 * 2048 * 64;
+__device__ __forceinline__ size_t qkv_off(int row, int head) {
+    if (row >= MP) return QKV_S_OFF + (size_t)(row - MP) * 1536 + head * 64;
+    const int b = row >> 11, t = row & 2047, sh = 2 * (head >> 3); return ((size_t)(b * 24 + head) * 2048 + (size_t)(t & ((1 << sh) - 1)) * (2048 >> sh) + (t >> sh)) * 64;
+}
 constexpr size_t MiB = 1u << 20;
-constexpr size_t WS_MOD = 1 * MiB, WS_ROPE = 3 * MiB, WS_WTIN = 4 * MiB, WS_WTGM = 44 * MiB, WS_WTATT = 48 * MiB, WS_WTO = 50 * MiB, WS_WMB = 55 * MiB,
-                 WS_H = 56 * MiB, WS_YA = 122 * MiB, WS_YB = 188 * MiB, WS_OG = 222 * MiB, WS_LSE = 320 * MiB, WS_MERGED = 324 * MiB,
-                 WS_T = 390 * MiB, WS_X = 520 * MiB,
+constexpr size_t WS_MOD = 1 * MiB, WS_ROPE = 3 * MiB, WS_WTIN = 4 * MiB, WS_WTCAT = 44 * MiB  , WS_WTO = 50 * MiB, WS_WMB = 55 * MiB,
+                 WS_H = 56 * MiB, WS_Y = 122 * MiB  , WS_OG = 222 * MiB, WS_LSE = 320 * MiB, WS_MERGED = 324 * MiB,
+                 WS_X = 520 * MiB,
                  WS_UZ = 650 * MiB, WS_GV = 715 * MiB, WS_Q = 780 * MiB, WS_K = 877 * MiB, WS_V = 974 * MiB, WS_ZB = 1071 * MiB, WS_SGA = 1104 * MiB, WS_SGB = 1169 * MiB, WS_END = 1234 * MiB;
 __host__ __device__ __forceinline__ int proj_src_col32(int nb) {
     const int pn = nb >> 3, wb = nb & 7, bj = wb >> 2, q4 = wb & 3;
@@ -113,7 +118,7 @@
                         *(u32x4*)(O + (size_t)(row0 + ai * HALF + m * 16) * ld + bj * HALF) = pack8(r0, r1); }
         } else if (pn < 24) {
             const bool isk = pn >= 18; const int head = 4 * (isk ? pn - 18 : pn - 12) + wc;
-            bf16_t* O = (bf16_t*)(ws + (isk ? ::WS_K : ::WS_Q)) + head * 64 + 8 * fq;
+            bf16_t* O = (bf16_t*)(ws + (isk ? ::WS_K : ::WS_Q)) + 8 * fq;
             const f32x2* rt = (const f32x2*)(ws + ::WS_ROPE);
 #pragma unroll
             for (int ai = 0; ai < 2; ++ai)
@@ -126,55 +131,50 @@
                     o1a[2] = xa[2] * cs1[0] - ya[2] * cs1[1]; o2a[2] = ya[2] * cs1[0] + xa[2] * cs1[1]; o1a[3] = xa[3] * cs1[2] - ya[3] * cs1[3]; o2a[3] = ya[3] * cs1[2] + xa[3] * cs1[3];
                     o1b[0] = xb[0] * cs2[0] - yb[0] * cs2[1]; o2b[0] = yb[0] * cs2[0] + xb[0] * cs2[1]; o1b[1] = xb[1] * cs2[2] - yb[1] * cs2[3]; o2b[1] = yb[1] * cs2[2] + xb[1] * cs2[3];
                     o1b[2] = xb[2] * cs3[0] - yb[2] * cs3[1]; o2b[2] = yb[2] * cs3[0] + xb[2] * cs3[1]; o1b[3] = xb[3] * cs3[2] - yb[3] * cs3[3]; o2b[3] = yb[3] * cs3[2] + xb[3] * cs3[3];
-                    bf16_t* op = O + (size_t)row * 1536; *(u32x4*)op = pack8(o1a, o1b); *(u32x4*)(op + 32) = pack8(o2a, o2b);
+                    bf16_t* op = O + ::qkv_off(row, head); *(u32x4*)op = pack8(o1a, o1b); *(u32x4*)(op + 32) = pack8(o2a, o2b);
                     if (isk) { float* ko = ::kv_out_ptr(out, l, row, head >> 3, 0); if (ko) { ko += (head & 7) * 64 + 8 * fq; *(f32x4*)ko = o1a; *(f32x4*)(ko + 4) = o1b; *(f32x4*)(ko + 32) = o2a; *(f32x4*)(ko + 36) = o2b; } } }
         } else {
-            bf16_t* O = (bf16_t*)(ws + ::WS_V) + 256 * (pn - 24) + 32 * wc + 8 * fq;
+            bf16_t* O = (bf16_t*)(ws + ::WS_V);
 #pragma unroll
             for (int ai = 0; ai < 2; ++ai)
 #pragma unroll
                 for (int m = 0; m < 4; ++m) { const int row = row0 + ai * HALF + m * 16;
 #pragma unroll
                     for (int bj = 0; bj < 2; ++bj) { const int col = 256 * (pn - 24) + bj * HALF + 32 * wc + 8 * fq;
-                        *(u32x4*)(O + (size_t)row * 1536 + bj * HALF) = pack8(acc[ai][bj][m][0], acc[ai][bj][m][1]);
+                        *(u32x4*)(O + ::qkv_off(row, col >> 6) + (col & 63)) = pack8(acc[ai][bj][m][0], acc[ai][bj][m][1]);
                         float* vo = ::kv_out_ptr(out, l, row, col >> 9, 1); if (vo) { vo += col & 511; *(f32x4*)vo = acc[ai][bj][m][0]; *(f32x4*)(vo + 4) = acc[ai][bj][m][1]; } } }
         }
     }
 };
-struct EpiGate1 {
-    static constexpr bool PERM = false, AFTER_DRAIN = false;
-    float* Tq; const bf16_t* G; int ldg;
+struct EpiMerge {
+    static constexpr bool PERM = true, AFTER_DRAIN = false;
+    const bf16_t* SGA; const bf16_t* SGB; bf16_t* O;
+    __device__ __forceinline__ void mid(f32x4 (&acc)[2][2][4][2], const Unit& u, int wr, int wc, int fr, int fq) const {
+        unsigned voff = (unsigned)(((wr * 64 + fr) * 1024 + wc * 32 + 8 * fq) * 2); asm volatile("" : "+v"(voff));
+        const size_t tb = ((size_t)u.pm * BM * 1024 + (size_t)u.pn * BM) * 2;
+        const char* pa = (const char*)SGA + tb; const char* pb = (const char*)SGB + tb;
+#pragma unroll
+        for (int ai = 0; ai < 2; ++ai)
+#pragma unroll
+            for (int m = 0; m < 4; ++m)
+#pragma unroll
+                for (int bj = 0; bj < 2; ++bj) { const int cb = ((ai * HALF + m * 16) * 1024 + bj * HALF) * 2; const u32x4 ga = *(const u32x4*)(pa + cb + voff), gb = *(const u32x4*)(pb + cb + voff);
+                    f32x4 r0, r1; r0[0] = ::bflo(ga.x) * __builtin_amdgcn_rcpf(::bflo(gb.x)); r0[1] = ::bfhi(ga.x) * __builtin_amdgcn_rcpf(::bfhi(gb.x)); r0[2] = ::bflo(ga.y) * __builtin_amdgcn_rcpf(::bflo(gb.y)); r0[3] = ::bfhi(ga.y) * __builtin_amdgcn_rcpf(::bfhi(gb.y));
+                    r1[0] = ::bflo(ga.z) * __builtin_amdgcn_rcpf(::bflo(gb.z)); r1[1] = ::bfhi(ga.z) * __builtin_amdgcn_rcpf(::bfhi(gb.z)); r1[2] = ::bflo(ga.w) * __builtin_amdgcn_rcpf(::bflo(gb.w)); r1[3] = ::bfhi(ga.w) * __builtin_amdgcn_rcpf(::bfhi(gb.w));
+                    acc[ai][bj][m][0] *= r0; acc[ai][bj][m][1] *= r1; if (bj == 1) asm volatile("" ::: "memory"); }
+    }
     __device__ __forceinline__ void operator()(const f32x4 (&acc)[2][2][4][2], const Unit& u, int wr, int wc, int fr, int fq) const {
-        const int row0 = u.pm * BM + wr * 64 + fr, col0 = u.pn * BM + wc * 32 + 4 * fq;
+        unsigned voff = (unsigned)(((wr * 64 + fr) * 1024 + wc * 32 + 8 * fq) * 2); asm volatile("" : "+v"(voff));
+        const size_t tb = ((size_t)u.pm * BM * 1024 + (size_t)u.pn * BM) * 2;
+        const char* pb = (const char*)SGB + tb; char* po = (char*)O + tb;
 #pragma unroll
         for (int ai = 0; ai < 2; ++ai)
 #pragma unroll
-            for (int m = 0; m < 4; ++m) { const size_t r = (size_t)(row0 + ai * HALF + m * 16);
-#pragma unroll
-                for (int bj = 0; bj < 2; ++bj)
-#pragma unroll
-                    for (int n = 0; n < 2; ++n) { const int c = col0 + bj * HALF + n * 16; const u32x2 gw = *(const u32x2*)(G + r * ldg + c);
-                        f32x4 o; o[0] = ::bflo(gw.x) * acc[ai][bj][m][n][0]; o[1] = ::bfhi(gw.x) * acc[ai][bj][m][n][1];
-                        o[2] = ::bflo(gw.y) * acc[ai][bj][m][n][2]; o[3] = ::bfhi(gw.y) * acc[ai][bj][m][n][3];
-                        *(f32x4*)(Tq + r * 1024 + c) = o; } }
-    }
-};
-struct EpiGate2 {
-    static constexpr bool PERM = false, AFTER_DRAIN = false;
-    const float* Tq; const bf16_t* G; int ldg; bf16_t* O;
-    __device__ __forceinline__ void operator()(const f32x4 (&acc)[2][2][4][2], const Unit& u, int wr, int wc, int fr, int fq) const {
-        const int row0 = u.pm * BM + wr * 64 + fr, col0 = u.pn * BM + wc * 32 + 4 * fq;
-#pragma unroll
-        for (int ai = 0; ai < 2; ++ai)
-#pragma unroll
-            for (int m = 0; m < 4; ++m) { const size_t r = (size_t)(row0 + ai * HALF + m * 16);
-#pragma unroll
-                for (int bj = 0; bj < 2; ++bj)
-#pragma unroll
-                    for (int n = 0; n < 2; ++n) { const int c = col0 + bj * HALF + n * 16; const u32x2 gw = *(const u32x2*)(G + r * ldg + c); const f32x4 t = *(const f32x4*)(Tq + r * 1024 + c);
-                        const float o0 = t[0] + ::bflo(gw.x) * acc[ai][bj][m][n][0], o1 = t[1] + ::bfhi(gw.x) * acc[ai][bj][m][n][1];
-                        const float o2 = t[2] + ::bflo(gw.y) * acc[ai][bj][m][n][2], o3 = t[3] + ::bfhi(gw.y) * acc[ai][bj][m][n][3];
-                        u32x2 w; w.x = cvt_pk_bf16(o0, o1); w.y = cvt_pk_bf16(o2, o3); *(u32x2*)(O + r * 1024 + c) = w; } }
+            for (int m = 0; m < 4; ++m)
+#pragma unroll
+                for (int bj = 0; bj < 2; ++bj) { const int cb = ((ai * HALF + m * 16) * 1024 + bj * HALF) * 2; const u32x4 gb = *(const u32x4*)(pb + cb + voff);
+                    f32x4 r0, r1; r0[0] = ::bflo(gb.x); r0[1] = ::bfhi(gb.x); r0[2] = ::bflo(gb.y); r0[3] = ::bfhi(gb.y); r1[0] = ::bflo(gb.z); r1[1] = ::bfhi(gb.z); r1[2] = ::bflo(gb.w); r1[3] = ::bfhi(gb.w);
+                    *(u32x4*)(po + cb + voff) = pack8(acc[ai][bj][m][0] * r0, acc[ai][bj][m][1] * r1); }
     }
 };
 struct EpiResid {
@@ -194,7 +194,7 @@
                         *(f32x4*)(xo + (size_t)r * 1024 + c) = xv + gv * acc[ai][bj][m][n]; } }
     }
 };
-template <class Epi, class Sched, bool ALIGN_EPI = false, bool SP2 = false>
+template <class Epi, class Sched, bool ALIGN_EPI = false, bool SP2 = false, int MID = -1  >
 __device__ __forceinline__ void gemm_phase(PG8_LAS unsigned char* lds, const Gemm g, const Sched& S, const Epi& E) {
     int tid_ = threadIdx.x; asm volatile("" : "+v"(tid_));
     const int tid = tid_, wid = __builtin_amdgcn_readfirstlane(tid >> 6), lane = tid & 63, wr = wid >> 2, wc = wid & 3, fr = lane & 15, fq = lane >> 4;
@@ -252,6 +252,7 @@
         const char* nA = has_next ? (const char*)g.A + (size_t)nxt.pm * tstep : cA; const char* nB = has_next ? (const char*)g.Bt + (size_t)nxt.pn * tstep : cB;
         for (int t = 0; t < nt; t += 2) {
             const bool last = (t == nt - 2);
+            if constexpr (MID >= 0) { if (t == MID) E.mid(acc, cur, wr, wc, fr, fq); asm volatile("" ::: "memory"); PG8_SCHED; }
             const char* a1 = cA + (size_t)(t + 1) * kstep;
             const char* a2 = last ? nA : cA + (size_t)(t + 2) * kstep; const char* b2 = last ? nB : cB + (size_t)(t + 2) * kstep;
             const char* a3 = a2 + kstep; const char* b3 = b2 + kstep;
@@ -314,6 +315,9 @@
 #undef PG8_SCHED
 }
 }
+#ifndef PROBE_DUP
+#define PROBE_DUP 0
+#endif
 
 constexpr size_t OG_STRIDE = (size_t)MROWS * 512;
 constexpr size_t LSE_STRIDE = (size_t)MROWS * 8;
@@ -346,7 +350,7 @@
     return v;
 }
 
-template <bool PROJ_ORDER> __device__ __forceinline__ void p0_transpose_item(const float* W, int K, int N, bf16* WT, LAS float* scr, int item, int lane) {
+template <bool PROJ_ORDER> __device__ __forceinline__ void p0_transpose_item(const float* W, int K, int N, bf16* WT, int ldw  , LAS float* scr, int item, int lane) {
     const int nblk = N / 32, kb = item / nblk, nb = item % nblk, k0 = 64 * kb, n0 = 32 * nb, ns = PROJ_ORDER ? proj_src_col32(nb) : n0;
 #pragma unroll 8
     for (int i = 0; i < 32; ++i) { const int kk = 2 * i + (lane >> 5); scr[kk * 33 + (lane & 31)] = W[(size_t)(k0 + kk) * N + ns + (lane & 31)]; }
@@ -355,7 +359,7 @@
 #pragma unroll
     for (int j = 0; j < 4; ++j) { const int n = (lane >> 3) + 8 * j; const LAS float* s = scr + (8 * c) * 33 + n;
         u32x4 o; o.x = pk2(s[0 * 33], s[1 * 33]); o.y = pk2(s[2 * 33], s[3 * 33]); o.z = pk2(s[4 * 33], s[5 * 33]); o.w = pk2(s[6 * 33], s[7 * 33]);
-        *(u32x4*)(WT + (size_t)(n0 + n) * K + k0 + 8 * c) = o; }
+        *(u32x4*)(WT + (size_t)(n0 + n) * ldw + k0 + 8 * c) = o; }
     asm volatile("s_waitcnt lgkmcnt(0)" ::: "memory");
 }
 
@@ -405,10 +409,10 @@
     constexpr int I_IN = 16 * 320, I_GM = 16 * 32, I_ATT = 8 * 32, I_O = 16 * 32, I_L = I_IN + I_GM + I_ATT + I_O;
     for (int it = gw; it < 2 * I_L; it += NGW) {
         const int l = it / I_L; int r = it % I_L;
-        if (r < I_IN) { p0_transpose_item<true>(w_in_ + (size_t)l * 1024 * NPROJ, 1024, NPROJ, (bf16*)(ws_ + WS_WTIN) + (size_t)l * NPROJ * 1024, scr, r, lane); continue; } r -= I_IN;
-        if (r < I_GM) { p0_transpose_item<false>(w_gm_out_ + (size_t)l * 1024 * 1024, 1024, 1024, (bf16*)(ws_ + WS_WTGM) + (size_t)l * 1024 * 1024, scr, r, lane); continue; } r -= I_GM;
-        if (r < I_ATT) { p0_transpose_item<false>(w_att_out_ + (size_t)l * 512 * 1024, 512, 1024, (bf16*)(ws_ + WS_WTATT) + (size_t)l * 1024 * 512, scr, r, lane); continue; } r -= I_ATT;
-        p0_transpose_item<false>(w_o_ + (size_t)l * 1024 * 1024, 1024, 1024, (bf16*)(ws_ + WS_WTO) + (size_t)l * 1024 * 1024, scr, r, lane);
+        if (r < I_IN) { p0_transpose_item<true>(w_in_ + (size_t)l * 1024 * NPROJ, 1024, NPROJ, (bf16*)(ws_ + WS_WTIN) + (size_t)l * NPROJ * 1024, 1024, scr, r, lane); continue; } r -= I_IN;
+        if (r < I_GM) { p0_transpose_item<false>(w_gm_out_ + (size_t)l * 1024 * 1024, 1024, 1024, (bf16*)(ws_ + WS_WTCAT) + (size_t)l * 1024 * 1536, 1536, scr, r, lane); continue; } r -= I_GM;
+        if (r < I_ATT) { p0_transpose_item<false>(w_att_out_ + (size_t)l * 512 * 1024, 512, 1024, (bf16*)(ws_ + WS_WTCAT) + (size_t)l * 1024 * 1536 + 1024, 1536, scr, r, lane); continue; } r -= I_ATT;
+        p0_transpose_item<false>(w_o_ + (size_t)l * 1024 * 1024, 1024, 1024, (bf16*)(ws_ + WS_WTO) + (size_t)l * 1024 * 1024, 1024, scr, r, lane);
     }
 }
 
@@ -443,7 +447,7 @@
     unsigned char* ws_ = a.ws(); const float* lng_ = a.gm_ln_g() + l * 1024; const float* lnb_ = a.gm_ln_b() + l * 1024; const float* bs_ = a.gm_bs() + (size_t)l * 1024; float* out_ = a.out();
     const int wave = __builtin_amdgcn_readfirstlane(tid >> 6), lane = tid & 63;
     const int m0 = ci < 256 ? ci * 128 : MP + (ci - 256) * 8, nrows = ci < 256 ? 128 : 8;
-    const bf16* GV = (const bf16*)(ws_ + WS_GV); const bf16* UZ = (const bf16*)(ws_ + WS_UZ); bf16* YA = (bf16*)(ws_ + WS_YA);
+    const bf16* GV = (const bf16*)(ws_ + WS_GV); const bf16* UZ = (const bf16*)(ws_ + WS_UZ); bf16* YA = (bf16*)(ws_ + WS_Y);
     LAS f32x2* stat = (LAS f32x2*)(lds + 131072);
     { const int nper = nrows >> 3;
       for (int rr = 0; rr < nper; ++rr) { const int row = wave * nper + rr; const bf16* pr = GV + (size_t)(m0 + row) * 1024;
@@ -503,7 +507,7 @@
                       for (int j4 = 0; j4 < 4; ++j4) { const int dcol = col0 + dhh * 32 + 8 * j4 + 4 * hi;
                           const u32x2 uw = *(const u32x2*)(UZ + m * 1024 + dcol);
                           u32x2 o; o.x = pk2(bflo(uw.x) * (acc[4 * j4 + 0] + bsv), bfhi(uw.x) * (acc[4 * j4 + 1] + bsv)); o.y = pk2(bflo(uw.y) * (acc[4 * j4 + 2] + bsv), bfhi(uw.y) * (acc[4 * j4 + 3] + bsv));
-                          *(u32x2*)(YA + m * 1024 + dcol) = o; } }
+                          *(u32x2*)(YA + m * 1536 + dcol) = o; } }
               } } }
       } }
     __syncthreads();
@@ -516,112 +520,125 @@
 __device__ __forceinline__ unsigned cvtpk(float lo, float hi) { unsigned r; asm volatile("v_cvt_pk_bf16_f32 %0, %1, %2" : "=v"(r) : "v"(lo), "v"(hi)); return r; }
 constexpr float ATT_SCALE2 = 0.125f * 1.4426950408889634f;
 
-template <int NT> __device__ __forceinline__ void attn_unit(const bf16* Qb, const bf16* Kb, const bf16* Vb, int pitch, int dil, int r, int qt, bf16* Og, float* Lg, LAS unsigned char* vst, int lane) {
+__device__ __forceinline__ void attn_unit_lds(LAS const unsigned char* lds, int slot0  , int qt, const bf16x8_t (&qf)[4], bf16* Og, float* Lg, int lane) {
     const int q32 = lane & 31, hi = lane >> 5;
-    const size_t qtok = (size_t)((32 * qt + q32) * dil + r);
-    bf16x8_t qf[4];
-#pragma unroll
-    for (int ks = 0; ks < 4; ++ks) qf[ks] = *(const bf16x8_t*)(Qb + qtok * pitch + 16 * ks + 8 * hi);
-    f32x16 st[NT];
-#pragma unroll
-    for (int ti = 0; ti < NT; ++ti) { const int kt = qt - (NT - 1) + ti;
-        const bf16* kp = Kb + (size_t)((32 * kt + q32) * dil + r) * pitch + 8 * hi;
-        const bf16x8_t k0 = *(const bf16x8_t*)kp, k1 = *(const bf16x8_t*)(kp + 16), k2 = *(const bf16x8_t*)(kp + 32), k3 = *(const bf16x8_t*)(kp + 48);
-        f32x16 acc;
-#pragma unroll
-        for (int j = 0; j < 16; ++j) acc[j] = 0.f;
-        acc = __builtin_amdgcn_mfma_f32_32x32x16_bf16(k0, qf[0], acc, 0, 0, 0); acc = __builtin_amdgcn_mfma_f32_32x32x16_bf16(k1, qf[1], acc, 0, 0, 0);
-        acc = __builtin_amdgcn_mfma_f32_32x32x16_bf16(k2, qf[2], acc, 0, 0, 0); acc = __builtin_amdgcn_mfma_f32_32x32x16_bf16(k3, qf[3], acc, 0, 0, 0);
-#pragma unroll
-        for (int j = 0; j < 16; ++j) { const int cr = crow(j, hi); bool valid = true;
-            if (NT == 5 && ti == 0) valid = cr >= q32;
-            if (ti == NT - 1) valid = valid && (cr <= q32);
-            st[ti][j] = valid ? acc[j] * ATT_SCALE2 : -1e30f; }
+    f32x16 st[5];
+#pragma unroll
+    for (int ti = 0; ti < 5; ++ti) { const int kt = qt - 4 + ti;
+        if (kt >= 0) { LAS const unsigned char* kb = lds + (slot0 + ti) * 4096 + q32 * 128; const int sw = (q32 >> 1) & 7; f32x16 acc;
+#pragma unroll
+            for (int j = 0; j < 16; ++j) acc[j] = 0.f;
+#pragma unroll
+            for (int ks = 0; ks < 4; ++ks) { const bf16x8_t kf = *(LAS const bf16x8_t*)(kb + (((2 * ks + hi) ^ sw) << 4)); acc = __builtin_amdgcn_mfma_f32_32x32x16_bf16(kf, qf[ks], acc, 0, 0, 0); }
+#pragma unroll
+            for (int j = 0; j < 16; ++j) { const int cr = crow(j, hi); bool valid = true;
+                if (ti == 0) valid = cr >= q32;
+                if (ti == 4) valid = cr <= q32;
+                st[ti][j] = valid ? acc[j] * ATT_SCALE2 : -1e30f; }
+        } else {
+#pragma unroll
+            for (int j = 0; j < 16; ++j) st[ti][j] = -1e30f; }
     }
     float mx = -1e30f;
 #pragma unroll
-    for (int ti = 0; ti < NT; ++ti)
+    for (int ti = 0; ti < 5; ++ti)
 #pragma unroll
         for (int j = 0; j < 16; ++j) mx = fmaxf(mx, st[ti][j]);
     mx = fmaxf(mx, __shfl_xor(mx, 32));
     float lsum = 0.f;
 #pragma unroll
-    for (int ti = 0; ti < NT; ++ti)
+    for (int ti = 0; ti < 5; ++ti)
 #pragma unroll
         for (int j = 0; j < 16; ++j) { st[ti][j] = __builtin_amdgcn_exp2f(st[ti][j] - mx); lsum += st[ti][j]; }
     lsum += __shfl_xor(lsum, 32);
     f32x16 o[2];
 #pragma unroll
     for (int j = 0; j < 16; ++j) { o[0][j] = 0.f; o[1][j] = 0.f; }
-#pragma unroll
-    for (int ti = 0; ti < NT; ++ti) { const int kt = qt - (NT - 1) + ti; LAS unsigned char* img = vst + (ti & 1) * 4096;
-#pragma unroll
-        for (int jj = 0; jj < 4; ++jj) { const int key = 8 * jj + (lane >> 3), c = lane & 7;
-            const u32x4 vv = *(const u32x4*)(Vb + (size_t)((32 * kt + key) * dil + r) * pitch + 8 * c);
-            *(LAS u32x4*)(img + (c >> 2) * 2048 + key * 64 + (c & 3) * 16) = vv; }
-#pragma unroll
-        for (int ks2 = 0; ks2 < 2; ++ks2) {
-            u32x4 pw; pw.x = cvtpk(st[ti][8 * ks2 + 0], st[ti][8 * ks2 + 1]); pw.y = cvtpk(st[ti][8 * ks2 + 2], st[ti][8 * ks2 + 3]); pw.z = cvtpk(st[ti][8 * ks2 + 4], st[ti][8 * ks2 + 5]); pw.w = cvtpk(st[ti][8 * ks2 + 6], st[ti][8 * ks2 + 7]);
-            const bf16x8_t pf = __builtin_bit_cast(bf16x8_t, pw);
-            const int gidx = lane >> 4, qp = (lane & 15) >> 2, pp = lane & 3;
-            LAS const unsigned char* rp = img + (16 * ks2 + 4 * (gidx >> 1) + qp) * 64 + (16 * (gidx & 1) + 4 * pp) * 2;
-#pragma unroll
-            for (int dh = 0; dh < 2; ++dh) { const s16x4_t lo = vtr(rp + dh * 2048), hi4 = vtr(rp + dh * 2048 + 8 * 64);
-                const bf16x8_t vf = (bf16x8_t){lo[0], lo[1], lo[2], lo[3], hi4[0], hi4[1], hi4[2], hi4[3]};
-                o[dh] = __builtin_amdgcn_mfma_f32_32x32x16_bf16(vf, pf, o[dh], 0, 0, 0); }
-        }
-    }
-    const float inv = 1.0f / lsum; bf16* op = Og + qtok * 512;
+    const int gidx = lane >> 4, qp = (lane & 15) >> 2, pp = lane & 3;
+#pragma unroll
+    for (int ti = 0; ti < 5; ++ti) { const int kt = qt - 4 + ti;
+        if (kt >= 0) { LAS const unsigned char* img = lds + 65536 + (slot0 + ti) * 4096;
+#pragma unroll
+            for (int ks2 = 0; ks2 < 2; ++ks2) {
+                u32x4 pw; pw.x = cvtpk(st[ti][8 * ks2 + 0], st[ti][8 * ks2 + 1]); pw.y = cvtpk(st[ti][8 * ks2 + 2], st[ti][8 * ks2 + 3]); pw.z = cvtpk(st[ti][8 * ks2 + 4], st[ti][8 * ks2 + 5]); pw.w = cvtpk(st[ti][8 * ks2 + 6], st[ti][8 * ks2 + 7]);
+                const bf16x8_t pf = __builtin_bit_cast(bf16x8_t, pw);
+                LAS const unsigned char* rp = img + (16 * ks2 + 4 * (gidx >> 1) + qp) * 64 + (16 * (gidx & 1) + 4 * pp) * 2;
+#pragma unroll
+                for (int dh = 0; dh < 2; ++dh) { const s16x4_t lo = vtr(rp + dh * 2048), hi4 = vtr(rp + dh * 2048 + 8 * 64);
+                    const bf16x8_t vf = (bf16x8_t){lo[0], lo[1], lo[2], lo[3], hi4[0], hi4[1], hi4[2], hi4[3]};
+                    o[dh] = __builtin_amdgcn_mfma_f32_32x32x16_bf16(vf, pf, o[dh], 0, 0, 0); } } }
+    }
+    const size_t qrow = (size_t)(32 * qt + q32);
+    const float inv = 1.0f / lsum; bf16* op = Og + qrow * 64;
 #pragma unroll
     for (int dh = 0; dh < 2; ++dh)
 #pragma unroll
         for (int j4 = 0; j4 < 4; ++j4) { u32x2 w; w.x = cvtpk(o[dh][4 * j4 + 0] * inv, o[dh][4 * j4 + 1] * inv); w.y = cvtpk(o[dh][4 * j4 + 2] * inv, o[dh][4 * j4 + 3] * inv);
             *(u32x2*)(op + 32 * dh + 8 * j4 + 4 * hi) = w; }
-    if (hi == 0) Lg[qtok * 8] = (mx + __builtin_amdgcn_logf(lsum)) * 0.6931471805599453f;
-}
-
-__device__ __forceinline__ void attn_prompt_item(const PT& a, int item, LAS unsigned char* lds, int tid) {
-    unsigned char* ws_ = a.ws();
-    const int wave = __builtin_amdgcn_readfirstlane(tid >> 6), lane = tid & 63; const int c = item & 3, h = (item >> 2) & 7, b = item >> 5;
-    const size_t qoff = (size_t)b * SEQ * 1536 + h * 64; bf16* OG = (bf16*)(ws_ + WS_OG) + (size_t)b * SEQ * 512 + h * 64; float* LSE = (float*)(ws_ + WS_LSE) + (size_t)b * SEQ * 8 + h;
-    LAS unsigned char* vst = lds + wave * 8192;
-    for (int i = 0; i < 6; ++i) { const int u = wave + 8 * i, g = u >> 4, j = u & 15;
-        int dil, r, qt; if (g == 0) { dil = 1; r = 0; qt = 16 * c + j; } else if (g == 1) { dil = 4; r = j >> 2; qt = 4 * c + (j & 3); } else { dil = 16; r = j; qt = c; }
-        const bf16* Qb = (const bf16*)(ws_ + WS_Q) + qoff + g * 512; const bf16* Kb = (const bf16*)(ws_ + WS_K) + qoff + g * 512; const bf16* Vb = (const bf16*)(ws_ + WS_V) + qoff + g * 512;
-        bf16* Og = OG + (size_t)g * OG_STRIDE; float* Lg = LSE + (size_t)g * LSE_STRIDE;
-        const int nt = qt >= 4 ? 5 : qt + 1;
-        switch (nt) {
-            case 1: attn_unit<1>(Qb, Kb, Vb, 1536, dil, r, qt, Og, Lg, vst, lane); break;
-            case 2: attn_unit<2>(Qb, Kb, Vb, 1536, dil, r, qt, Og, Lg, vst, lane); break;
-            case 3: attn_unit<3>(Qb, Kb, Vb, 1536, dil, r, qt, Og, Lg, vst, lane); break;
-            case 4: attn_unit<4>(Qb, Kb, Vb, 1536, dil, r, qt, Og, Lg, vst, lane); break;
-            default: attn_unit<5>(Qb, Kb, Vb, 1536, dil, r, qt, Og, Lg, vst, lane); break;
-        }
+    if (hi == 0) Lg[qrow] = (mx + __builtin_amdgcn_logf(lsum)) * 0.6931471805599453f;
+}
+
+template <int MODE  > __device__ __forceinline__ void attn_prompt_item(const PT& a, int item, LAS unsigned char* lds, int tid) {
+    unsigned char* ws_ = a.ws(); const int wave = __builtin_amdgcn_readfirstlane(tid >> 6), lane = tid & 63, q32 = lane & 31, hi = lane >> 5;
+    const int c2 = item & 1, h = (item >> 1) & 7, b = item >> 4;
+    const bf16* QA = (const bf16*)(ws_ + WS_Q); const bf16* KA = (const bf16*)(ws_ + WS_K); const bf16* VA = (const bf16*)(ws_ + WS_V);
+    int soff, doff;
+    if (wave < 4) { const int rr = 8 * wave + (lane >> 3), sp = lane & 7; soff = rr * 64 + ((sp ^ ((rr >> 1) & 7)) << 3); doff = wave * 1024; }
+    else { const int ci = wave - 4, dh = ci >> 1, kk = ci & 1; soff = (16 * kk + (lane >> 2)) * 64 + dh * 32 + (lane & 3) * 8; doff = 65536 + dh * 2048 + kk * 1024; }
+    const bf16* src = wave < 4 ? KA : VA;
+    if (MODE & 3) for (int o = 0; o < 12; ++o) {
+        int g, n, r_w, qt_w, slot0;
+        if (o < 4) { g = 0; n = 2048; r_w = 0; qt_w = 32 * c2 + 8 * o + wave; slot0 = wave; }
+        else if (o < 8) { g = 1; n = 512; r_w = o - 4; qt_w = 8 * c2 + wave; slot0 = wave; }
+        else { g = 2; n = 128; r_w = 4 * (o - 8) + (wave >> 1); qt_w = 2 * c2 + (wave & 1); slot0 = 4 * (wave >> 1) + qt_w - 4; }
+        const size_t grow0 = (size_t)(b * 24 + g * 8 + h) * 2048;
+        __syncthreads();
+        if (MODE & 1) { if (g < 2) { const int qt0 = qt_w - wave; const size_t base = (grow0 + (size_t)r_w * n) * 64;
+#pragma unroll
+            for (int i = 0; i < 12; ++i) { const int kt = qt0 - 4 + i; if (kt >= 0)
+                __builtin_amdgcn_global_load_lds((const unsigned*)(src + base + (size_t)kt * 2048 + soff), (LAS unsigned*)(lds + doff + i * 4096), 16, 0, 0); }
+        } else { const int ktmax = 2 * c2 + 1;
+#pragma unroll
+            for (int i = 0; i < 16; ++i) { const int rr = i >> 2, kt = i & 3; if (kt <= ktmax)
+                __builtin_amdgcn_global_load_lds((const unsigned*)(src + (grow0 + (size_t)(4 * (o - 8) + rr) * n + 32 * kt) * 64 + soff), (LAS unsigned*)(lds + doff + i * 4096), 16, 0, 0); }
+        } }
+        bf16x8_t qf[4]; { const bf16* qp = QA + (grow0 + (size_t)r_w * n + 32 * qt_w + q32) * 64 + 8 * hi;
+#pragma unroll
+            for (int ks = 0; ks < 4; ++ks) qf[ks] = *(const bf16x8_t*)(qp + 16 * ks); }
+        asm volatile("s_waitcnt vmcnt(0)" ::: "memory");
+        __syncthreads();
+        const size_t orow0 = (size_t)((g * NBATCH + b) * 8 + h) * 2048 + (size_t)r_w * n;
+        if (MODE & 2) attn_unit_lds(lds, slot0, qt_w, qf, (bf16*)(ws_ + (MODE == 7 ? WS_OG : WS_MERGED)) + orow0 * 64, (float*)(ws_ + (MODE == 7 ? WS_LSE : WS_MERGED)) + orow0, lane);
     }
     __syncthreads();
-    { const size_t t = (size_t)(512 * c + tid); const float l0 = LSE[t * 8], l1 = LSE[LSE_STRIDE + t * 8], l2 = LSE[2 * LSE_STRIDE + t * 8];
-      const float mx = fmaxf(l0, fmaxf(l1, l2)); float w0 = __expf(l0 - mx), w1 = __expf(l1 - mx), w2 = __expf(l2 - mx); const float inv = 1.0f / (w0 + w1 + w2); w0 *= inv; w1 *= inv; w2 *= inv;
-      const bf16* zp = (const bf16*)(ws_ + WS_ZB) + ((size_t)b * SEQ + t) * 512 + h * 64; bf16* yp = (bf16*)(ws_ + WS_YB) + ((size_t)b * SEQ + t) * 512 + h * 64;
-#pragma unroll 2
-      for (int k8 = 0; k8 < 8; ++k8) {
-          const u32x4 a0 = *(const u32x4*)(OG + t * 512 + 8 * k8), a1 = *(const u32x4*)(OG + OG_STRIDE + t * 512 + 8 * k8), a2 = *(const u32x4*)(OG + 2 * OG_STRIDE + t * 512 + 8 * k8), zb = *(const u32x4*)(zp + 8 * k8);
-          u32x4 o;
-          o.x = pk2((w0 * bflo(a0.x) + w1 * bflo(a1.x) + w2 * bflo(a2.x)) * bflo(zb.x), (w0 * bfhi(a0.x) + w1 * bfhi(a1.x) + w2 * bfhi(a2.x)) * bfhi(zb.x));
-          o.y = pk2((w0 * bflo(a0.y) + w1 * bflo(a1.y) + w2 * bflo(a2.y)) * bflo(zb.y), (w0 * bfhi(a0.y) + w1 * bfhi(a1.y) + w2 * bfhi(a2.y)) * bfhi(zb.y));
-          o.z = pk2((w0 * bflo(a0.z) + w1 * bflo(a1.z) + w2 * bflo(a2.z)) * bflo(zb.z), (w0 * bfhi(a0.z) + w1 * bfhi(a1.z) + w2 * bfhi(a2.z)) * bfhi(zb.z));
-          o.w = pk2((w0 * bflo(a0.w) + w1 * bflo(a1.w) + w2 * bflo(a2.w)) * bflo(zb.w), (w0 * bfhi(a0.w) + w1 * bfhi(a1.w) + w2 * bfhi(a2.w)) * bfhi(zb.w));
-          *(u32x4*)(yp + 8 * k8) = o; }
+    if (MODE & 4) {
+        const bf16* OG = (const bf16*)(ws_ + WS_OG); const float* LSE = (const float*)(ws_ + WS_LSE); const int c8 = tid & 7;
+#pragma unroll 4
+        for (int ps = 0; ps < 16; ++ps) { const int t = 1024 * c2 + 64 * ps + (tid >> 3);
+            size_t ro[3];
+#pragma unroll
+            for (int g = 0; g < 3; ++g) ro[g] = (size_t)((g * NBATCH + b) * 8 + h) * 2048 + (size_t)(t & ((1 << (2 * g)) - 1)) * (2048 >> (2 * g)) + (t >> (2 * g));
+            const float l0 = LSE[ro[0]], l1 = LSE[ro[1]], l2 = LSE[ro[2]];
+            const u32x4 a0 = *(const u32x4*)(OG + ro[0] * 64 + 8 * c8), a1 = *(const u32x4*)(OG + ro[1] * 64 + 8 * c8), a2 = *(const u32x4*)(OG + ro[2] * 64 + 8 * c8);
+            const u32x4 zb = *(const u32x4*)((const bf16*)(ws_ + WS_ZB) + ((size_t)b * SEQ + t) * 512 + h * 64 + 8 * c8);
+            const float mx = fmaxf(l0, fmaxf(l1, l2)); float w0 = __expf(l0 - mx), w1 = __expf(l1 - mx), w2 = __expf(l2 - mx); const float inv = 1.0f / (w0 + w1 + w2); w0 *= inv; w1 *= inv; w2 *= inv;
+            u32x4 ov;
+            ov.x = pk2((w0 * bflo(a0.x) + w1 * bflo(a1.x) + w2 * bflo(a2.x)) * bflo(zb.x), (w0 * bfhi(a0.x) + w1 * bfhi(a1.x) + w2 * bfhi(a2.x)) * bfhi(zb.x));
+            ov.y = pk2((w0 * bflo(a0.y) + w1 * bflo(a1.y) + w2 * bflo(a2.y)) * bflo(zb.y), (w0 * bfhi(a0.y) + w1 * bfhi(a1.y) + w2 * bfhi(a2.y)) * bfhi(zb.y));
+            ov.z = pk2((w0 * bflo(a0.z) + w1 * bflo(a1.z) + w2 * bflo(a2.z)) * bflo(zb.z), (w0 * bfhi(a0.z) + w1 * bfhi(a1.z) + w2 * bfhi(a2.z)) * bfhi(zb.z));
+            ov.w = pk2((w0 * bflo(a0.w) + w1 * bflo(a1.w) + w2 * bflo(a2.w)) * bflo(zb.w), (w0 * bfhi(a0.w) + w1 * bfhi(a1.w) + w2 * bfhi(a2.w)) * bfhi(zb.w));
+            *(u32x4*)((bf16*)(ws_ + WS_Y) + ((size_t)b * SEQ + t) * 1536 + 1024 + h * 64 + 8 * c8) = ov; }
     }
 }
 
 __device__ __forceinline__ void attn_sample_item(const PT& a, int l, int item, LAS unsigned char* lds, int tid) {
     unsigned char* ws_ = a.ws(); const float* cache0_ = a.cache0(); const float* cache1_ = a.cache1(); const float* cache2_ = a.cache2();
     const int wave = __builtin_amdgcn_readfirstlane(tid >> 6), lane = tid & 63; const int b = item >> 3, t = item & 7; const int h = lane >> 3, ds = (lane & 7) * 8;
-    const bf16* QA = (const bf16*)(ws_ + WS_Q); const bf16* KA = (const bf16*)(ws_ + WS_K); const bf16* VA = (const bf16*)(ws_ + WS_V); const size_t m = (size_t)MP + item;
+    const bf16* QA = (const bf16*)(ws_ + WS_Q) + QKV_S_OFF; const bf16* KA = (const bf16*)(ws_ + WS_K) + QKV_S_OFF; const bf16* VA = (const bf16*)(ws_ + WS_V) + QKV_S_OFF; const size_t m = (size_t)MP + item;
     LAS float* PO = (LAS float*)(lds + 65536); LAS float* PM = (LAS float*)(lds + 65536 + 49152); LAS float* PL = PM + 192;
     for (int g = 0; g < 3; ++g) { const int dil = g == 0 ? 1 : g == 1 ? 4 : 16, nprev = 128 * dil;
         const float* cache = (g == 0 ? cache0_ : g == 1 ? cache1_ : cache2_) + ((size_t)l * DBATCH + b) * nprev * 1024;
-        float q[8]; { const u32x4 w = *(const u32x4*)(QA + m * 1536 + g * 512 + h * 64 + ds);
+        float q[8]; { const u32x4 w = *(const u32x4*)(QA + (size_t)item * 1536 + g * 512 + h * 64 + ds);
             q[0] = bflo(w.x) * ATT_SCALE2; q[1] = bfhi(w.x) * ATT_SCALE2; q[2] = bflo(w.y) * ATT_SCALE2; q[3] = bfhi(w.y) * ATT_SCALE2; q[4] = bflo(w.z) * ATT_SCALE2; q[5] = bfhi(w.z) * ATT_SCALE2; q[6] = bflo(w.w) * ATT_SCALE2; q[7] = bfhi(w.w) * ATT_SCALE2; }
         float o[8];
 #pragma unroll
@@ -632,7 +649,7 @@
             float kf[8][8], vf[8][8];
 #pragma unroll
             for (int u = 0; u < 8; ++u) { const int j = jb + u <= j1 ? jb + u : j1; const int idx = nprev + t - dil * j;
-                if (idx >= nprev) { const size_t ko = ((size_t)MP + b * 8 + (idx - nprev)) * 1536 + g * 512 + h * 64 + ds; const u32x4 kw = *(const u32x4*)(KA + ko), vw = *(const u32x4*)(VA + ko);
+                if (idx >= nprev) { const size_t ko = (size_t)(b * 8 + (idx - nprev)) * 1536 + g * 512 + h * 64 + ds; const u32x4 kw = *(const u32x4*)(KA + ko), vw = *(const u32x4*)(VA + ko);
                     kf[u][0] = bflo(kw.x); kf[u][1] = bfhi(kw.x); kf[u][2] = bflo(kw.y); kf[u][3] = bfhi(kw.y); kf[u][4] = bflo(kw.z); kf[u][5] = bfhi(kw.z); kf[u][6] = bflo(kw.w); kf[u][7] = bfhi(kw.w);
                     vf[u][0] = bflo(vw.x); vf[u][1] = bfhi(vw.x); vf[u][2] = bflo(vw.y); vf[u][3] = bfhi(vw.y); vf[u][4] = bflo(vw.z); vf[u][5] = bfhi(vw.z); vf[u][6] = bflo(vw.w); vf[u][7] = bfhi(vw.w);
                 } else { const float* kp = cache + (size_t)idx * 1024 + h * 64 + ds; const f32x4 k0 = *(const f32x4*)kp, k1 = *(const f32x4*)(kp + 4), v0 = *(const f32x4*)(kp + 512), v1 = *(const f32x4*)(kp + 516);
@@ -660,15 +677,86 @@
 #pragma unroll
       for (int p = 0; p < 24; ++p) { const float w = __builtin_amdgcn_exp2f(PM[p * 8 + hh] - M); L += w * PL[p * 8 + hh]; acc += w * PO[p * 512 + tid]; }
       const float zb = bf2f(((const bf16*)(ws_ + WS_ZB))[m * 512 + tid]);
-      ((bf16*)(ws_ + WS_YB))[m * 512 + tid] = (bf16)f2bf(acc / L * zb); }
+      ((bf16*)(ws_ + WS_Y))[m * 1536 + 1024 + tid] = (bf16)f2bf(acc / L * zb); }
     __syncthreads();
 }
 
 __device__ __forceinline__ void attn_phase(const PT& a, int l, LAS unsigned char* lds, int tid, int bid, int G) {
-    for (int it = bid; it < MS; it += G) attn_sample_item(a, l, it, lds, tid);
-    for (int it = bid; it < NBATCH * 8 * 4; it += G) attn_prompt_item(a, it, lds, tid);
-}
-
+    for (int rep_ = 0; rep_ < (PROBE_DUP == 8 ? 2 : 1); ++rep_) for (int it = bid; it < MS; it += G) attn_sample_item(a, l, it, lds, tid);
+    for (int it = bid; it < NBATCH * 8 * 2; it += G) attn_prompt_item<7>(a, it, lds, tid);
+    if (PROBE_DUP >= 9 && PROBE_DUP <= 13) { __syncthreads(); for (int it = bid; it < NBATCH * 8 * 2; it += G) attn_prompt_item<PROBE_DUP == 9 ? 7 : PROBE_DUP == 10 ? 3 : PROBE_DUP == 11 ? 4 : PROBE_DUP == 12 ? 1 : 2>(a, it, lds, tid); }
+}
+
+#define XB_TMO      128
+#define XB_XCNT(j)  (256  + 64 * (j))
+#define XB_XSUB(j)  (1280 + 64 * (j))
+#define XB_XGEN(j)  (2304 + 64 * (j))
+#define XB_TOP      3328
+#define XB_TOPGEN   3392
+#define XCD_BAR_WORDS 3456
+#define XB_SPIN_CAP (1u << 18)
+
+__device__ __forceinline__ unsigned xb_ld(unsigned* p)              { return __hip_atomic_load(p, __ATOMIC_RELAXED, __HIP_MEMORY_SCOPE_AGENT); }
+__device__ __forceinline__ unsigned xb_add(unsigned* p, unsigned v) { return __hip_atomic_fetch_add(p, v, __ATOMIC_RELAXED, __HIP_MEMORY_SCOPE_AGENT); }
+__device__ __forceinline__ unsigned xb_xcc_id() { return (unsigned)__builtin_amdgcn_s_getreg((3 << 11) | 20) & 0xFu; }
+#define XB_SPIN(cond, bar) do { unsigned _sp = 0; while (cond) { __builtin_amdgcn_s_sleep(1); \
+    if ((++_sp & 255u) == 0u) { if (xb_ld(&(bar)[XB_TMO])) break; if (_sp > XB_SPIN_CAP) { atomicAdd(&(bar)[XB_TMO], 1u); break; } } } } while (0)
+
+struct XcdBarrier {
+    unsigned* bar; unsigned x;
+    volatile LAS unsigned* st;
+};
+
+__device__ __forceinline__ XcdBarrier xcd_barrier_post(unsigned* bar, volatile LAS unsigned* st) {
+    XcdBarrier b; b.bar = bar; b.x = xb_xcc_id(); b.st = st;
+    if (threadIdx.x == 0) (void)xb_add(&bar[XB_XCNT(b.x)], 1u);
+    return b;
+}
+__device__ __forceinline__ void xcd_barrier_complete(unsigned* bar, unsigned x, unsigned& nloc, unsigned& nx) {
+    const unsigned G = gridDim.x * gridDim.y * gridDim.z;
+    unsigned sum, cnt, mine, sp = 0u;
+    for (;;) {
+        sum = 0u; cnt = 0u; mine = 0u;
+#pragma unroll
+        for (unsigned j = 0; j < 16; ++j) { const unsigned c = xb_ld(&bar[XB_XCNT(j)]); sum += c; cnt += (c > 0u) ? 1u : 0u; mine = (j == x) ? c : mine; }
+        if (sum == G) break;
+        __builtin_amdgcn_s_sleep(1);
+        if ((++sp & 255u) == 0u) { if (xb_ld(&bar[XB_TMO])) break; if (sp > XB_SPIN_CAP) { atomicAdd(&bar[XB_TMO], 1u); break; } }
+    }
+    nloc = mine > 0u ? mine : 1u; nx = cnt > 0u ? cnt : 1u;
+}
+
+__device__ __forceinline__ void xcd_barrier(const XcdBarrier& b) {
+    asm volatile("s_waitcnt vmcnt(0)" ::: "memory");
+    __syncthreads();
+    if (threadIdx.x == 0) {
+        unsigned* bar = b.bar;
+        __builtin_amdgcn_s_waitcnt(0);
+        unsigned nloc = b.st[0], nx = b.st[1];
+        if (nloc == 0u) { xcd_barrier_complete(bar, b.x, nloc, nx); b.st[0] = nloc; b.st[1] = nx; }
+        const unsigned old = xb_add(&bar[XB_XSUB(b.x)], 1u);
+        const unsigned gen = old / nloc;
+        if (old + 1u == (gen + 1u) * nloc) {
+            __builtin_amdgcn_fence(__ATOMIC_RELEASE, "agent");
+            asm volatile("s_waitcnt vmcnt(0)" ::: "memory");
+            const unsigned og = xb_add(&bar[XB_TOP], 1u);
+            const unsigned tg = og / nx;
+            if (og + 1u == (tg + 1u) * nx) xb_add(&bar[XB_TOPGEN], 1u);
+            else XB_SPIN(xb_ld(&bar[XB_TOPGEN]) == tg, bar);
+            __builtin_amdgcn_fence(__ATOMIC_ACQUIRE, "agent");
+            xb_add(&bar[XB_XGEN(b.x)], 1u);
+            asm volatile("s_waitcnt vmcnt(0)" ::: "memory");
+        } else {
+            XB_SPIN(xb_ld(&bar[XB_XGEN(b.x)]) == gen, bar);
+            __builtin_amdgcn_fence(__ATOMIC_ACQUIRE, "agent");
+            asm volatile("s_waitcnt vmcnt(0)" ::: "memory");
+        }
+    }
+    __syncthreads();
+}
+
+#define GSYNC() do { XcdBarrier xb_; xb_.bar = (unsigned*)a.ws(); xb_.x = xb_xcc_id(); xb_.st = (volatile LAS unsigned*)(lds + PTAB_OFF + 256); xcd_barrier(xb_); if (PROBE_DUP == 14) xcd_barrier(xb_); } while (0)
+#define REP(k) for (int rep_ = 0; rep_ < ((PROBE_DUP == (k)) ? 2 : 1); ++rep_)
 
 __global__ void __launch_bounds__(NTHREADS, 2) hybrid_step_fwd(Args ka) {
     extern __shared__ __attribute__((aligned(16))) unsigned char lds_raw[];
@@ -679,35 +767,35 @@
       if (threadIdx.x == 0) { pt[0] = (unsigned long long)ka.x_prompt; pt[1] = (unsigned long long)ka.x_sample; pt[2] = (unsigned long long)ka.cache0; pt[3] = (unsigned long long)ka.cache1; pt[4] = (unsigned long long)ka.cache2;
           pt[5] = (unsigned long long)ka.c_prompt; pt[6] = (unsigned long long)ka.c_sample; pt[7] = (unsigned long long)ka.w_ada; pt[8] = (unsigned long long)ka.b_ada; pt[9] = (unsigned long long)ka.norm_g;
           pt[10] = (unsigned long long)ka.w_in; pt[11] = (unsigned long long)ka.gm_ln_g; pt[12] = (unsigned long long)ka.gm_ln_b; pt[13] = (unsigned long long)ka.gm_ws; pt[14] = (unsigned long long)ka.gm_bs;
+          pt[32] = 0ull;
           pt[15] = (unsigned long long)ka.w_gm_out; pt[16] = (unsigned long long)ka.w_att_out; pt[17] = (unsigned long long)ka.w_o; pt[18] = (unsigned long long)ka.final_g; pt[19] = (unsigned long long)ka.out; pt[20] = (unsigned long long)ka.ws; }
       __syncthreads(); }
     PT a; a.t = (LAS const unsigned long long*)(lds + PTAB_OFF);
+    (void)xcd_barrier_post((unsigned*)ka.ws, (volatile LAS unsigned*)(lds + PTAB_OFF + 256));
 #define TID() ({ int t_ = threadIdx.x; asm volatile("" : "+v"(t_)); t_; })
 #define WSP(T, off) ((T*)(a.ws() + (off)))
 
-    p0_phase(a, lds, TID(), bid, G);
+    REP(6) { p0_phase(a, lds, TID(), bid, G); __syncthreads(); }
     grid.sync();
-    norm_phase(a, 0, nullptr, TID(), bid, G);
-    grid.sync();
+    REP(7) norm_phase(a, 0, nullptr, TID(), bid, G);
+    GSYNC();
     for (int l = 0; l < 2; ++l) {
-        { pg8::Gemm g{WSP(bf16, WS_H), WSP(bf16, WS_WTIN) + (size_t)l * NPROJ * 1024, MROWS, NPROJ, 1024}; pg8::StaticOrder S; S.init(MROWS, NPROJ, G, bid);
+        REP(1) { pg8::Gemm g{WSP(bf16, WS_H), WSP(bf16, WS_WTIN) + (size_t)l * NPROJ * 1024, MROWS, NPROJ, 1024}; pg8::StaticOrder S; S.init(MROWS, NPROJ, G, bid);
           pg8::EpiProj E{a.ws(), a.out(), l}; pg8::gemm_phase<pg8::EpiProj, pg8::StaticOrder, true, true>(lds, g, S, E); }
-        grid.sync();
-        spatial_phase(a, l, lds, TID(), bid, G);
-        attn_phase(a, l, lds, TID(), bid, G);
-        grid.sync();
-        { pg8::Gemm g{WSP(bf16, WS_YA), WSP(bf16, WS_WTGM) + (size_t)l * 1024 * 1024, MROWS, 1024, 1024}; pg8::StaticOrder S; S.init(MROWS, 1024, G, bid);
-          pg8::EpiGate1 E{WSP(float, WS_T), WSP(bf16, WS_SGA), 1024}; pg8::gemm_phase<pg8::EpiGate1, pg8::StaticOrder, true, true>(lds, g, S, E); }
-        { pg8::Gemm g{WSP(bf16, WS_YB), WSP(bf16, WS_WTATT) + (size_t)l * 1024 * 512, MROWS, 1024, 512}; pg8::StaticOrder S; S.init(MROWS, 1024, G, bid);
-          pg8::EpiGate2 E{WSP(float, WS_T), WSP(bf16, WS_SGB), 1024, WSP(bf16, WS_MERGED)}; pg8::gemm_phase<pg8::EpiGate2, pg8::StaticOrder, true, true>(lds, g, S, E); }
-        grid.sync();
-        { pg8::Gemm g{WSP(bf16, WS_MERGED), WSP(bf16, WS_WTO) + (size_t)l * 1024 * 1024, MROWS, 1024, 1024}; pg8::StaticOrder S; S.init(MROWS, 1024, G, bid);
+        GSYNC();
+        REP(2) spatial_phase(a, l, lds, TID(), bid, G);
+        REP(3) attn_phase(a, l, lds, TID(), bid, G);
+        GSYNC();
+        REP(4) { pg8::Gemm g{WSP(bf16, WS_Y), WSP(bf16, WS_WTCAT) + (size_t)l * 1024 * 1536, MROWS, 1024, 1536}; pg8::StaticOrder S; S.init(MROWS, 1024, G, bid);
+          pg8::EpiMerge E{WSP(bf16, WS_SGA), WSP(bf16, WS_SGB), WSP(bf16, WS_MERGED)}; pg8::gemm_phase<pg8::EpiMerge, pg8::StaticOrder, true, true, 16>(lds, g, S, E); }
+        GSYNC();
+        for (int rep_ = 0; rep_ < ((PROBE_DUP == 5 && l == 0) ? 2 : 1); ++rep_) { pg8::Gemm g{WSP(bf16, WS_MERGED), WSP(bf16, WS_WTO) + (size_t)l * 1024 * 1024, MROWS, 1024, 1024}; pg8::StaticOrder S; S.init(MROWS, 1024, G, bid);
           float* XB = WSP(float, WS_X);
           pg8::EpiResid E{l == 0 ? a.x_prompt() : XB, l == 0 ? a.x_sample() : XB + (size_t)MP * 1024, WSP(float, WS_MOD) + (size_t)l * NCOND * 3072 + 2048, XB};
           pg8::gemm_phase<pg8::EpiResid, pg8::StaticOrder, true, true>(lds, g, S, E); }
-        grid.sync();
-        norm_phase(a, l + 1, WSP(float, WS_X), TID(), bid, G);
-        if (l == 0) grid.sync();
+        GSYNC();
+        REP(7) norm_phase(a, l + 1, WSP(float, WS_X), TID(), bid, G);
+        if (l == 0) GSYNC();
     }
 }
 
@@ -729,6 +817,7 @@
     a.w_in = (const float*)d_in[10]; a.gm_ln_g = (const float*)d_in[11]; a.gm_ln_b = (const float*)d_in[12]; a.gm_ws = (const float*)d_in[13]; a.gm_bs = (const float*)d_in[14];
     a.w_gm_out = (const float*)d_in[15]; a.w_att_out = (const float*)d_in[16]; a.w_o = (const float*)d_in[17]; a.final_g = (const float*)d_in[18];
     a.out = (float*)d_out; a.ws = (unsigned char*)d_ws;
+    if (hipMemsetAsync(d_ws, 0, 16384, stream) != hipSuccess) { fprintf(stderr, "kernel_launch: hipMemsetAsync failed\n"); return; }
     void* args[] = {&a};
     hipError_t e = hipLaunchCooperativeKernel((const void*)hybrid_step_fwd, dim3(grid), dim3(NTHREADS), args, LDS_BYTES, stream);
     if (e != hipSuccess) fprintf(stderr, "kernel_launch: cooperative launch failed: %s (grid %d)\n", hipGetErrorString(e), grid);
```

Measured after the change: 2.992 ms. 1.2x faster.
